# Optimization experiments

Measured on AMD Instinct MI355X. Metric: run time of the kernel, lower is better.

Reference implementation:

```python
"""Hybrid autoregressive decoder trunk of DEPTH post-norm (DeepNorm) layers.

Even layers: stick-breaking attention heads and multi-head latent attention (MLA) heads run as
parallel head groups (one combined input projection, outputs concatenated, one output projection).
Odd layers: short gated convolution mixer y = W_out(B * conv3(C * (W_in x))).
Every layer: macaron pair of half-step SwiGLU FFNs, one before and one after the token mixer.
Each sub-layer: x <- LayerNorm(alpha * x + sublayer(x)), alpha = (2*DEPTH)^(1/4).

Input  x: (BATCH, SEQ, D_MODEL) float32
Output  : (BATCH, SEQ, D_MODEL)
"""
import jax, jax.numpy as jnp
from jax import lax

D_MODEL = 1024
BATCH = 4
SEQ = 8192
DEPTH = 4

Q_BLOCK = 128
SB_HEADS = 8
SB_HEAD_DIM = 64
MLA_HEADS = 8
MLA_NOPE_DIM = 64
MLA_ROPE_DIM = 32
MLA_V_DIM = 64
MLA_Q_RANK = 768
MLA_KV_RANK = 256
ROPE_THETA = 10000.0
CONV_WIDTH = D_MODEL
CONV_K = 3
D_FF = 2816
LN_EPS = 1e-5
RMS_EPS = 1e-6
DEEPNORM_ALPHA = (2 * DEPTH) ** 0.25
DEEPNORM_BETA = (8 * DEPTH) ** -0.25
N_EVEN = (DEPTH + 1) // 2
N_ODD = DEPTH // 2
SB_WIDTH = SB_HEADS * SB_HEAD_DIM
MLA_WIDTH = MLA_HEADS * MLA_V_DIM
MIX_IN_SPLITS = (SB_WIDTH, 2 * SB_WIDTH, 3 * SB_WIDTH,
                 3 * SB_WIDTH + MLA_Q_RANK, 3 * SB_WIDTH + MLA_Q_RANK + MLA_KV_RANK)
MIX_IN_WIDTH = 3 * SB_WIDTH + MLA_Q_RANK + MLA_KV_RANK + MLA_ROPE_DIM


def layer_norm(x, g, b):
    xf = x.astype(jnp.float32)
    mu = jnp.mean(xf, -1, keepdims=True)
    var = jnp.mean(jnp.square(xf - mu), -1, keepdims=True)
    y = (xf - mu) * lax.rsqrt(var + LN_EPS) * g.astype(jnp.float32) + b.astype(jnp.float32)
    return y.astype(x.dtype)


def rms_norm(x, g):
    xf = x.astype(jnp.float32)
    y = xf * lax.rsqrt(jnp.mean(xf * xf, -1, keepdims=True) + RMS_EPS) * g.astype(jnp.float32)
    return y.astype(x.dtype)


def swiglu(x, w_gate, w_up, w_down):
    return (jax.nn.silu(x @ w_gate) * (x @ w_up)) @ w_down


def rope_tables(seq, dtype):
    inv_freq = ROPE_THETA ** (-jnp.arange(0, MLA_ROPE_DIM, 2, dtype=jnp.float32) / MLA_ROPE_DIM)
    ang = jnp.arange(seq, dtype=jnp.float32)[:, None] * inv_freq[None, :]
    return jnp.cos(ang).astype(dtype), jnp.sin(ang).astype(dtype)


def apply_rope(x, cos, sin):
    half = x.shape[-1] // 2
    x1, x2 = x[..., :half], x[..., half:]
    return jnp.concatenate([x1 * cos - x2 * sin, x2 * cos + x1 * sin], axis=-1)


def to_blocks(t):
    b, s = t.shape[:2]
    return t.reshape(b, s // Q_BLOCK, Q_BLOCK, *t.shape[2:]).swapaxes(0, 1)


def from_blocks(t):
    nb, b, qb = t.shape[:3]
    return t.swapaxes(0, 1).reshape(b, nb * qb, *t.shape[3:])


def stick_breaking_attention(q, k, v):
    """q, k, v: (B, S, H, d). Strictly causal stick-breaking attention, no positional encoding.
    A[t,s] = beta[t,s] * prod_{s<j<t} (1 - beta[t,j]), beta = sigmoid(q_t.k_s / sqrt(d))."""
    seq, d = q.shape[1], q.shape[-1]
    scale = d ** -0.5
    key_pos = jnp.arange(seq)

    def one_block(args):
        qb, blk = args
        q_pos = blk * Q_BLOCK + jnp.arange(Q_BLOCK)
        z = jnp.einsum('bqhd,bkhd->bhqk', qb, k, preferred_element_type=jnp.float32) * scale
        past = key_pos[None, :] < q_pos[:, None]
        log_beta = jax.nn.log_sigmoid(z)
        log_not = jnp.where(past, log_beta - z, 0.0)
        later = lax.cumsum(log_not, axis=3, reverse=True) - log_not
        w = jnp.where(past, jnp.exp(log_beta + later), 0.0)
        return jnp.einsum('bhqk,bkhd->bqhd', w.astype(v.dtype), v)

    out = lax.map(one_block, (to_blocks(q), jnp.arange(seq // Q_BLOCK)))
    return from_blocks(out)


def mla_attention(q_nope, q_rope, k_nope, k_rope, v):
    """q_nope, k_nope: (B,S,H,dn); q_rope: (B,S,H,dr); k_rope: (B,S,dr) shared by all heads;
    v: (B,S,H,dv). Causal softmax attention (self included)."""
    seq = q_nope.shape[1]
    scale = (MLA_NOPE_DIM + MLA_ROPE_DIM) ** -0.5
    key_pos = jnp.arange(seq)

    def one_block(args):
        qn, qr, blk = args
        q_pos = blk * Q_BLOCK + jnp.arange(Q_BLOCK)
        s = (jnp.einsum('bqhd,bkhd->bhqk', qn, k_nope, preferred_element_type=jnp.float32)
             + jnp.einsum('bqhr,bkr->bhqk', qr, k_rope, preferred_element_type=jnp.float32)) * scale
        s = jnp.where(key_pos[None, :] <= q_pos[:, None], s, -jnp.inf)
        p = jax.nn.softmax(s, axis=-1)
        return jnp.einsum('bhqk,bkhd->bqhd', p.astype(v.dtype), v)

    out = lax.map(one_block, (to_blocks(q_nope), to_blocks(q_rope), jnp.arange(seq // Q_BLOCK)))
    return from_blocks(out)


def attention_group_mixer(x, w_in, q_norm_g, w_uq, kv_norm_g, w_ukv, w_out, cos, sin):
    """Parallel head groups: stick-breaking (8 heads) | MLA (8 heads). x: (B,S,D)."""
    b, s, _ = x.shape
    q_sb, k_sb, v_sb, c_q, c_kv, k_rope = jnp.split(x @ w_in, MIX_IN_SPLITS, axis=-1)
    sb_shape = (b, s, SB_HEADS, SB_HEAD_DIM)
    out_sb = stick_breaking_attention(q_sb.reshape(sb_shape), k_sb.reshape(sb_shape),
                                      v_sb.reshape(sb_shape)).reshape(b, s, SB_WIDTH)
    q = (rms_norm(c_q, q_norm_g) @ w_uq).reshape(b, s, MLA_HEADS, MLA_NOPE_DIM + MLA_ROPE_DIM)
    q_nope = q[..., :MLA_NOPE_DIM]
    q_rope = apply_rope(q[..., MLA_NOPE_DIM:], cos[:, None, :], sin[:, None, :])
    kv = (rms_norm(c_kv, kv_norm_g) @ w_ukv).reshape(b, s, MLA_HEADS, MLA_NOPE_DIM + MLA_V_DIM)
    k_nope, v = kv[..., :MLA_NOPE_DIM], kv[..., MLA_NOPE_DIM:]
    k_rope = apply_rope(k_rope, cos, sin)
    out_mla = mla_attention(q_nope, q_rope, k_nope, k_rope, v).reshape(b, s, MLA_WIDTH)
    return jnp.concatenate([out_sb, out_mla], axis=-1) @ w_out


def short_conv_mixer(x, w_in, conv_w, w_out):
    """y = W_out(B * conv3(C * h)), [B, C, h] = x W_in; causal depthwise width-3 conv."""
    gate_b, gate_c, h = jnp.split(x @ w_in, 3, axis=-1)
    u = gate_c * h
    conv = lax.conv_general_dilated(
        u, conv_w[:, None, :], window_strides=(1,), padding=[(CONV_K - 1, 0)],
        dimension_numbers=('NWC', 'WIO', 'NWC'), feature_group_count=CONV_WIDTH)
    return (gate_b * conv) @ w_out


def _dense(key, shape, fan_in, scale=1.0):
    return jax.random.normal(key, shape, jnp.float32) * (scale * fan_in ** -0.5)


def setup_inputs(seed: int = 0) -> dict:
    key = jax.random.key(seed)
    ks = jax.random.split(key, 16)
    n = lambda k, shape: jax.random.normal(k, shape, jnp.float32)
    mix_out_in = SB_WIDTH + MLA_WIDTH
    return {
        "x": n(ks[0], (BATCH, SEQ, D_MODEL)),
        "ln_g": 1.0 + 0.02 * n(ks[1], (DEPTH, 3, D_MODEL)),
        "ln_b": 0.02 * n(ks[2], (DEPTH, 3, D_MODEL)),
        "ffn_w_gate": _dense(ks[3], (DEPTH, 2, D_MODEL, D_FF), D_MODEL),
        "ffn_w_up": _dense(ks[4], (DEPTH, 2, D_MODEL, D_FF), D_MODEL),
        "ffn_w_down": _dense(ks[5], (DEPTH, 2, D_FF, D_MODEL), D_FF, DEEPNORM_BETA),
        "mix_w_in": _dense(ks[6], (N_EVEN, D_MODEL, MIX_IN_WIDTH), D_MODEL),
        "mla_q_norm_g": 1.0 + 0.02 * n(ks[7], (N_EVEN, MLA_Q_RANK)),
        "mla_w_uq": _dense(ks[8], (N_EVEN, MLA_Q_RANK, MLA_HEADS * (MLA_NOPE_DIM + MLA_ROPE_DIM)), MLA_Q_RANK),
        "mla_kv_norm_g": 1.0 + 0.02 * n(ks[9], (N_EVEN, MLA_KV_RANK)),
        "mla_w_ukv": _dense(ks[10], (N_EVEN, MLA_KV_RANK, MLA_HEADS * (MLA_NOPE_DIM + MLA_V_DIM)), MLA_KV_RANK),
        "mix_w_out": _dense(ks[11], (N_EVEN, mix_out_in, D_MODEL), mix_out_in, DEEPNORM_BETA),
        "conv_w_in": _dense(ks[12], (N_ODD, D_MODEL, 3 * CONV_WIDTH), D_MODEL),
        "conv_w": _dense(ks[13], (N_ODD, CONV_K, CONV_WIDTH), CONV_K),
        "conv_w_out": _dense(ks[14], (N_ODD, CONV_WIDTH, D_MODEL), CONV_WIDTH, DEEPNORM_BETA),
    }


def reference(x, ln_g, ln_b, ffn_w_gate, ffn_w_up, ffn_w_down, mix_w_in, mla_q_norm_g, mla_w_uq,
              mla_kv_norm_g, mla_w_ukv, mix_w_out, conv_w_in, conv_w, conv_w_out):
    cos, sin = rope_tables(x.shape[1], x.dtype)
    for layer in range(DEPTH):
        j = layer // 2
        f1 = swiglu(x, ffn_w_gate[layer, 0], ffn_w_up[layer, 0], ffn_w_down[layer, 0])
        x = layer_norm(DEEPNORM_ALPHA * x + 0.5 * f1, ln_g[layer, 0], ln_b[layer, 0])
        if layer % 2 == 0:
            m = attention_group_mixer(x, mix_w_in[j], mla_q_norm_g[j], mla_w_uq[j], mla_kv_norm_g[j],
                                      mla_w_ukv[j], mix_w_out[j], cos, sin)
        else:
            m = short_conv_mixer(x, conv_w_in[j], conv_w[j], conv_w_out[j])
        x = layer_norm(DEEPNORM_ALPHA * x + m, ln_g[layer, 1], ln_b[layer, 1])
        f2 = swiglu(x, ffn_w_gate[layer, 1], ffn_w_up[layer, 1], ffn_w_down[layer, 1])
        x = layer_norm(DEEPNORM_ALPHA * x + 0.5 * f2, ln_g[layer, 2], ln_b[layer, 2])
    return x
```

## Files before the change

kernel.hip:

```cpp
#include <hip/hip_runtime.h>
#include <hip/hip_cooperative_groups.h>
#include <cstdio>
#include <cstdint>
#include <cmath>
namespace cg = cooperative_groups;
namespace pg8 {
#define PG8_LAS __attribute__((address_space(3)))
typedef unsigned short bf16_t;
typedef short bf16x8 __attribute__((ext_vector_type(8)));
typedef float f32x4 __attribute__((ext_vector_type(4)));
typedef unsigned u32x4 __attribute__((ext_vector_type(4)));
constexpr int BM = 256, BK = 64, HALF = 128, HTB = HALF * BK * 2  , STAGE_BYTES = 8 * HTB, NXCD = 8, WGM = 8;

__host__ __device__ __forceinline__ int lds_byte(int r, int c) { const int st = (r >> 4) * 2 + (c >> 5), rr = r & 15, cc = c & 31, ob = rr * 64 + cc * 2; return st * 1024 + (ob ^ (((ob >> 9) & 1) << 5)); }
__host__ __device__ __forceinline__ void stage_rc(int b, int& R, int& C) { const int st = b / 1024, sb = b % 1024, swz = sb ^ (((sb >> 9) & 1) << 5); R = (st >> 1) * 16 + swz / 64; C = (st & 1) * 32 + (swz % 64) / 2; }
__host__ __device__ __forceinline__ int perm32(int rho) { const int n = rho >> 4, i = rho & 15; return 8 * (i >> 2) + 4 * n + (i & 3); }

struct Unit { int pm, pn; };
struct Gemm { const bf16_t* A; const bf16_t* Bt; int M, N, K; };

struct StaticOrder {
    int nM, nN, nwg, G, c;
    __host__ __device__ void init(int M, int N, int G_, int c_) { nM = M / BM; nN = N / BM; nwg = nM * nN; G = G_; c = c_; }
    __host__ __device__ bool next(int i, Unit& u) const {
        const long L = (long)i * G + c; if (L >= nwg) return false;
        int wgid = (int)L; { const int q = nwg / NXCD, r = nwg % NXCD, xcd = wgid % NXCD, off = wgid / NXCD; wgid = (xcd < r ? xcd * (q + 1) : r * (q + 1) + (xcd - r) * q) + off; }
        const int nig = WGM * nN, gid = wgid / nig, fm = gid * WGM, gsz = (nM - fm) < WGM ? (nM - fm) : WGM;
        u.pm = fm + ((wgid % nig) % gsz); u.pn = (wgid % nig) / gsz; return true;
    }
    __device__ __forceinline__ void a_ready(const Unit&) const {}
    __device__ __forceinline__ void done(const Unit&) const {}
};

__device__ __forceinline__ unsigned cvt_pk_bf16(float lo, float hi) { unsigned r; asm volatile("v_cvt_pk_bf16_f32 %0, %1, %2" : "=v"(r) : "v"(lo), "v"(hi)); return r; }
typedef unsigned u32x2 __attribute__((ext_vector_type(2)));
__device__ __forceinline__ u32x4 pack8(const f32x4 v0, const f32x4 v1) { u32x4 w; w.x = cvt_pk_bf16(v0[0], v0[1]); w.y = cvt_pk_bf16(v0[2], v0[3]); w.z = cvt_pk_bf16(v1[0], v1[1]); w.w = cvt_pk_bf16(v1[2], v1[3]); return w; }
__device__ __forceinline__ f32x4 shfl32(const f32x4 v) { f32x4 p; p[0] = __shfl_xor(v[0], 32); p[1] = __shfl_xor(v[1], 32); p[2] = __shfl_xor(v[2], 32); p[3] = __shfl_xor(v[3], 32); return p; }
__device__ __forceinline__ f32x4 rope4(const f32x4 v, const float* cosT, const float* sinT, int pos, int fq, int n) {
    const f32x4 p = shfl32(v); const int i0 = (8 * fq + 4 * n) & 15;
    const f32x4 c = *(const f32x4*)(cosT + pos * 16 + i0), s = *(const f32x4*)(sinT + pos * 16 + i0);
    return fq < 2 ? v * c - p * s : v * c + p * s;
}
struct EpiSwiGLU { static constexpr bool PERM = true, AFTER_DRAIN = false; bf16_t* O; int ldc;
    __device__ __forceinline__ void operator()(const f32x4 (&acc)[2][2][4][2], const Unit& u, int wr, int wc, int fr, int fq) const {
        const int row0 = u.pm * BM + wr * 64 + fr, col0 = u.pn * HALF + wc * 32 + 8 * fq;
#pragma unroll
        for (int ai = 0; ai < 2; ++ai)
#pragma unroll
            for (int m = 0; m < 4; ++m) { bf16_t* rowp = O + (size_t)(row0 + ai * HALF + m * 16) * ldc + col0; f32x4 h[2];
#pragma unroll
                for (int n = 0; n < 2; ++n) { const f32x4 g = acc[ai][0][m][n], up = acc[ai][1][m][n];
#pragma unroll
                    for (int e = 0; e < 4; ++e) h[n][e] = g[e] * __builtin_amdgcn_rcpf(1.0f + __builtin_amdgcn_exp2f(-1.4426950408889634f * g[e])) * up[e]; }
                *(u32x4*)rowp = pack8(h[0], h[1]); }
    }
};
struct EpiResid { static constexpr bool PERM = false, AFTER_DRAIN = false; const float* base; float* out; float alpha, s;
    __device__ __forceinline__ void operator()(const f32x4 (&acc)[2][2][4][2], const Unit& u, int wr, int wc, int fr, int fq) const {
        const int row0 = u.pm * BM + wr * 64 + fr, col0 = u.pn * BM + wc * 32 + 4 * fq;
#pragma unroll
        for (int ai = 0; ai < 2; ++ai)
#pragma unroll
            for (int m = 0; m < 4; ++m) { const size_t off = (size_t)(row0 + ai * HALF + m * 16) * 1024 + col0;
#pragma unroll
                for (int bj = 0; bj < 2; ++bj)
#pragma unroll
                    for (int n = 0; n < 2; ++n) { const size_t p = off + bj * HALF + n * 16; const f32x4 bs = *(const f32x4*)(base + p); *(f32x4*)(out + p) = bs * alpha + acc[ai][bj][m][n] * s; }
                asm volatile("" ::: "memory"); }
    }
};
struct EpiMixIn { static constexpr bool PERM = true, AFTER_DRAIN = false;
    bf16_t *sb, *cq, *ckv, *kr; float *ssq_q, *ssq_kv; const float *cosT, *sinT; float qscale;
    __device__ __forceinline__ void operator()(const f32x4 (&acc)[2][2][4][2], const Unit& u, int wr, int wc, int fr, int fq) const {
        const int pn = u.pn, row0 = u.pm * BM + wr * 64 + fr;
        if (pn <= 9) {
            bf16_t* base; int ldc, colt; float sc = 1.f; float* ssq = nullptr;
            if (pn < 6) { base = sb; ldc = 1536; colt = pn * 256; if (pn < 2) sc = qscale; }
            else if (pn < 9) { base = cq; ldc = 768; colt = (pn - 6) * 256; ssq = ssq_q; }
            else { base = ckv; ldc = 256; colt = 0; ssq = ssq_kv; }
            const int col0 = colt + wc * 32 + 8 * fq;
#pragma unroll
            for (int ai = 0; ai < 2; ++ai)
#pragma unroll
                for (int m = 0; m < 4; ++m) { const int r = row0 + ai * HALF + m * 16; bf16_t* rowp = base + (size_t)r * ldc + col0; float ss = 0.f;
#pragma unroll
                    for (int bj = 0; bj < 2; ++bj) { const f32x4 v0 = acc[ai][bj][m][0] * sc, v1 = acc[ai][bj][m][1] * sc;
                        ss += (v0[0] * v0[0] + v0[1] * v0[1]) + (v0[2] * v0[2] + v0[3] * v0[3]) + (v1[0] * v1[0] + v1[1] * v1[1]) + (v1[2] * v1[2] + v1[3] * v1[3]);
                        *(u32x4*)(rowp + bj * HALF) = pack8(v0, v1); }
                    if (ssq) { ss += __shfl_xor(ss, 16); ss += __shfl_xor(ss, 32); if (fq == 0) atomicAdd(ssq + r, ss); } }
        } else if (wc == 0) {
#pragma unroll
            for (int ai = 0; ai < 2; ++ai)
#pragma unroll
                for (int m = 0; m < 4; ++m) { const int r = row0 + ai * HALF + m * 16, pos = r & 8191;
                    const f32x4 v0 = rope4(acc[ai][0][m][0], cosT, sinT, pos, fq, 0), v1 = rope4(acc[ai][0][m][1], cosT, sinT, pos, fq, 1);
                    *(u32x4*)(kr + (size_t)r * 32 + 8 * fq) = pack8(v0, v1); }
        }
    }
};
struct EpiQ { static constexpr bool PERM = true, AFTER_DRAIN = false; bf16_t* Q; const float* ssq; const float *cosT, *sinT; float c2;
    __device__ __forceinline__ void operator()(const f32x4 (&acc)[2][2][4][2], const Unit& u, int wr, int wc, int fr, int fq) const {
        const int row0 = u.pm * BM + wr * 64 + fr, col0 = u.pn * BM + wc * 32 + 8 * fq;
#pragma unroll
        for (int ai = 0; ai < 2; ++ai)
#pragma unroll
            for (int m = 0; m < 4; ++m) { const int r = row0 + ai * HALF + m * 16, pos = r & 8191; const float rs = c2 / sqrtf(ssq[r] * (1.0f / 768.0f) + 1e-6f);
#pragma unroll
                for (int bj = 0; bj < 2; ++bj) { const int G = 8 * u.pn + 4 * bj + wc; f32x4 v0 = acc[ai][bj][m][0] * rs, v1 = acc[ai][bj][m][1] * rs;
                    if (G % 3 == 2) { v0 = rope4(v0, cosT, sinT, pos, fq, 0); v1 = rope4(v1, cosT, sinT, pos, fq, 1); }
                    *(u32x4*)(Q + (size_t)r * 768 + col0 + bj * HALF) = pack8(v0, v1); } }
    }
};
struct EpiKV { static constexpr bool PERM = true, AFTER_DRAIN = false; bf16_t* KV; const float* ssq;
    __device__ __forceinline__ void operator()(const f32x4 (&acc)[2][2][4][2], const Unit& u, int wr, int wc, int fr, int fq) const {
        const int row0 = u.pm * BM + wr * 64 + fr, col0 = u.pn * BM + wc * 32 + 8 * fq;
#pragma unroll
        for (int ai = 0; ai < 2; ++ai)
#pragma unroll
            for (int m = 0; m < 4; ++m) { const int r = row0 + ai * HALF + m * 16; const float rs = 1.0f / sqrtf(ssq[r] * (1.0f / 256.0f) + 1e-6f);
#pragma unroll
                for (int bj = 0; bj < 2; ++bj) *(u32x4*)(KV + (size_t)r * 1024 + col0 + bj * HALF) = pack8(acc[ai][bj][m][0] * rs, acc[ai][bj][m][1] * rs); }
    }
};
struct EpiConvIn { static constexpr bool PERM = true, AFTER_DRAIN = false; bf16_t *U, *GB;
    __device__ __forceinline__ void operator()(const f32x4 (&acc)[2][2][4][2], const Unit& u, int wr, int wc, int fr, int fq) const {
        const int row0 = u.pm * BM + wr * 64 + fr, pn = u.pn;
#pragma unroll
        for (int ai = 0; ai < 2; ++ai)
#pragma unroll
            for (int m = 0; m < 4; ++m) { const size_t r = (size_t)(row0 + ai * HALF + m * 16);
                if (pn < 8) *(u32x4*)(U + r * 1024 + pn * HALF + wc * 32 + 8 * fq) = pack8(acc[ai][0][m][0] * acc[ai][1][m][0], acc[ai][0][m][1] * acc[ai][1][m][1]);
                else {
#pragma unroll
                    for (int bj = 0; bj < 2; ++bj) *(u32x4*)(GB + r * 1024 + (pn - 8) * BM + bj * HALF + wc * 32 + 8 * fq) = pack8(acc[ai][bj][m][0], acc[ai][bj][m][1]); } }
    }
};
template <class Epi, class Sched, bool ALIGN_EPI = false, bool SP2 = false>
__device__ __forceinline__ void gemm_phase(PG8_LAS unsigned char* lds, const Gemm g, const Sched& S, const Epi& E) {
    int tid_l = threadIdx.x; asm volatile("" : "+v"(tid_l)); const int tid = tid_l, wid = __builtin_amdgcn_readfirstlane(tid >> 6), lane = tid & 63, wr = wid >> 2, wc = wid & 3, fr = lane & 15, fq = lane >> 4;
    const int K = g.K, nt = K / BK;
    unsigned voffA[2], voffB[2];
#pragma unroll
    for (int i = 0; i < 2; ++i) { int R, C; stage_rc(tid * 16 + i * 8192, R, C); const int Rb = Epi::PERM ? ((R & ~31) + perm32(R & 31)) : R;
        voffA[i] = (unsigned)(R * K + C) * 2u; voffB[i] = (unsigned)(Rb * K + C) * 2u; }
    const size_t kstep = (size_t)(BK * 2);
    const size_t hstep = (size_t)HALF * K * 2;
    const size_t tstep = 2 * hstep;
    const unsigned ldsw = (unsigned)wid * 1024u;
    const int aoff = lds_byte(wr * 64 + fr, fq * 8), boff = lds_byte(wc * 32 + fr, fq * 8);
#define PG8_SA(b, h) (((b) * 2 + (h)) * HTB)
#define PG8_SB(b, h) ((4 + (b) * 2 + (h)) * HTB)
#define PG8_STAGE(bufoff, gbase, voff) do { _Pragma("unroll") for (int _i = 0; _i < 2; ++_i) \
        __builtin_amdgcn_global_load_lds((const unsigned*)((const char*)(gbase) + (voff)[_i]), (PG8_LAS unsigned*)(lds + (bufoff) + ldsw + _i * 8192), 16, 0, 0); } while (0)
#define PG8_LDA(dst, b, h) do { _Pragma("unroll") for (int m = 0; m < 4; ++m) _Pragma("unroll") for (int k = 0; k < 2; ++k) dst[m][k] = *(const PG8_LAS bf16x8*)(lds + PG8_SA(b, h) + aoff + m * 2048 + k * 1024); } while (0)
#define PG8_LDB(dst, b, h) do { _Pragma("unroll") for (int n = 0; n < 2; ++n) _Pragma("unroll") for (int k = 0; k < 2; ++k) dst[n][k] = *(const PG8_LAS bf16x8*)(lds + PG8_SB(b, h) + boff + n * 2048 + k * 1024); } while (0)
#define PG8_MMA(ai, bj, At, Bt) do { __builtin_amdgcn_s_setprio(1); _Pragma("unroll") for (int m = 0; m < 4; ++m) _Pragma("unroll") for (int n = 0; n < 2; ++n) _Pragma("unroll") for (int k = 0; k < 2; ++k) \
        acc[ai][bj][m][n] = __builtin_amdgcn_mfma_f32_16x16x32_bf16(Bt[n][k], At[m][k], acc[ai][bj][m][n], 0, 0, 0); __builtin_amdgcn_s_setprio(0); } while (0)
#define PG8_WAIT_V(n) asm volatile("s_waitcnt vmcnt(" #n ")" ::: "memory")
#define PG8_WAIT_L(n) asm volatile("s_waitcnt lgkmcnt(" #n ")" ::: "memory")
#define PG8_BAR __builtin_amdgcn_s_barrier()
#define PG8_SCHED __builtin_amdgcn_sched_barrier(0)
    Unit cur, nxt; int ui = 0;
    if (!S.next(0, cur)) return;
    f32x4 acc[2][2][4][2];
#pragma unroll
    for (int a = 0; a < 2; ++a)
#pragma unroll
        for (int b = 0; b < 2; ++b)
#pragma unroll
            for (int m = 0; m < 4; ++m)
#pragma unroll
                for (int n = 0; n < 2; ++n) acc[a][b][m][n] = (f32x4){0.f, 0.f, 0.f, 0.f};
    bf16x8 At[4][2], B0[2][2], B1[2][2];
    const char* cA = (const char*)g.A + (size_t)cur.pm * tstep; const char* cB = (const char*)g.Bt + (size_t)cur.pn * tstep;
    S.a_ready(cur);
    if constexpr (SP2) {
        PG8_STAGE(PG8_SB(0, 0), cB, voffB); PG8_STAGE(PG8_SB(0, 1), cB + hstep, voffB); PG8_STAGE(PG8_SA(0, 0), cA, voffA); PG8_STAGE(PG8_SA(0, 1), cA + hstep, voffA);
        if (wr == 1) PG8_BAR;
        PG8_WAIT_V(2); PG8_BAR;
        PG8_STAGE(PG8_SB(1, 0), cB + kstep, voffB); PG8_STAGE(PG8_SA(1, 0), cA + kstep, voffA); PG8_STAGE(PG8_SB(1, 1), cB + hstep + kstep, voffB);
        PG8_WAIT_V(6); PG8_BAR;
    } else {
        PG8_STAGE(PG8_SB(0, 0), cB, voffB); PG8_STAGE(PG8_SA(0, 0), cA, voffA); PG8_STAGE(PG8_SB(0, 1), cB + hstep, voffB); PG8_STAGE(PG8_SA(0, 1), cA + hstep, voffA);
        if (wr == 1) PG8_BAR;
        PG8_WAIT_V(4); PG8_BAR;
        PG8_STAGE(PG8_SB(1, 0), cB + kstep, voffB); PG8_STAGE(PG8_SA(1, 0), cA + kstep, voffA); PG8_STAGE(PG8_SB(1, 1), cB + hstep + kstep, voffB);
        PG8_WAIT_V(6); PG8_BAR;
    }
    for (;;) {
        const bool has_next = S.next(ui + 1, nxt);
        const char* nA = has_next ? (const char*)g.A + (size_t)nxt.pm * tstep : cA; const char* nB = has_next ? (const char*)g.Bt + (size_t)nxt.pn * tstep : cB;
        for (int t = 0; t < nt; t += 2) {
            const bool last = (t == nt - 2);
            const char* a1 = cA + (size_t)(t + 1) * kstep;
            const char* a2 = last ? nA : cA + (size_t)(t + 2) * kstep; const char* b2 = last ? nB : cB + (size_t)(t + 2) * kstep;
            const char* a3 = a2 + kstep; const char* b3 = b2 + kstep;
            if (last && has_next) S.a_ready(nxt);
            if constexpr (SP2) {
            PG8_LDB(B0, 0, 0); PG8_LDB(B1, 0, 1); PG8_SCHED; PG8_LDA(At, 0, 0); PG8_STAGE(PG8_SA(1, 1), a1 + hstep, voffA);
            PG8_WAIT_V(8); PG8_WAIT_L(0); PG8_BAR; PG8_MMA(0, 0, At, B0); PG8_MMA(0, 1, At, B1); PG8_BAR; PG8_SCHED;
            PG8_LDA(At, 0, 1); PG8_STAGE(PG8_SB(0, 0), b2, voffB); PG8_STAGE(PG8_SB(0, 1), b2 + hstep, voffB); PG8_STAGE(PG8_SA(0, 0), a2, voffA);
            PG8_WAIT_V(8); PG8_WAIT_L(0); PG8_BAR; PG8_MMA(1, 0, At, B0); PG8_MMA(1, 1, At, B1); PG8_BAR; PG8_SCHED;
            PG8_LDB(B0, 1, 0); PG8_LDB(B1, 1, 1); PG8_SCHED; PG8_LDA(At, 1, 0); PG8_STAGE(PG8_SA(0, 1), a2 + hstep, voffA);
            PG8_WAIT_V(8); PG8_WAIT_L(0); PG8_BAR; PG8_MMA(0, 0, At, B0); PG8_MMA(0, 1, At, B1); PG8_BAR; PG8_SCHED;
            PG8_LDA(At, 1, 1); PG8_STAGE(PG8_SB(1, 0), b3, voffB); PG8_STAGE(PG8_SB(1, 1), b3 + hstep, voffB); PG8_STAGE(PG8_SA(1, 0), a3, voffA);
            PG8_WAIT_V(8); PG8_WAIT_L(0); PG8_BAR; PG8_MMA(1, 0, At, B0); PG8_MMA(1, 1, At, B1); PG8_BAR; PG8_SCHED;
            } else {
            PG8_LDB(B0, 0, 0); PG8_SCHED; PG8_LDA(At, 0, 0); PG8_STAGE(PG8_SA(1, 1), a1 + hstep, voffA);
            PG8_WAIT_L(8); PG8_BAR; PG8_WAIT_L(0); PG8_MMA(0, 0, At, B0); PG8_BAR; PG8_SCHED;
            PG8_LDB(B1, 0, 1); PG8_STAGE(PG8_SB(0, 0), b2, voffB);
            PG8_BAR; PG8_WAIT_L(0); PG8_MMA(0, 1, At, B1); PG8_BAR;
            PG8_LDA(At, 0, 1); PG8_STAGE(PG8_SA(0, 0), a2, voffA);
            PG8_BAR; PG8_WAIT_L(0); PG8_MMA(1, 0, At, B0); PG8_BAR; PG8_SCHED;
            PG8_STAGE(PG8_SB(0, 1), b2 + hstep, voffB);
            PG8_WAIT_V(6); PG8_BAR; PG8_MMA(1, 1, At, B1); PG8_BAR;
            PG8_LDB(B0, 1, 0); PG8_SCHED; PG8_LDA(At, 1, 0); PG8_STAGE(PG8_SA(0, 1), a2 + hstep, voffA);
            PG8_WAIT_L(8); PG8_BAR; PG8_WAIT_L(0); PG8_MMA(0, 0, At, B0); PG8_BAR; PG8_SCHED;
            PG8_LDB(B1, 1, 1); PG8_STAGE(PG8_SB(1, 0), b3, voffB);
            PG8_BAR; PG8_WAIT_L(0); PG8_MMA(0, 1, At, B1); PG8_BAR;
            PG8_LDA(At, 1, 1); PG8_STAGE(PG8_SA(1, 0), a3, voffA);
            PG8_BAR; PG8_WAIT_L(0); PG8_MMA(1, 0, At, B0); PG8_BAR; PG8_SCHED;
            PG8_STAGE(PG8_SB(1, 1), b3 + hstep, voffB);
            PG8_WAIT_V(6); PG8_BAR; PG8_MMA(1, 1, At, B1); PG8_BAR;
            }
        }
        if constexpr (ALIGN_EPI) { if (wr == 0) PG8_BAR; }
        if constexpr (!Epi::AFTER_DRAIN) { E(acc, cur, wr, wc, fr, fq); S.done(cur); }
        if (!has_next) break;
#pragma unroll
        for (int a = 0; a < 2; ++a)
#pragma unroll
            for (int b = 0; b < 2; ++b)
#pragma unroll
                for (int m = 0; m < 4; ++m)
#pragma unroll
                    for (int n = 0; n < 2; ++n) acc[a][b][m][n] = (f32x4){0.f, 0.f, 0.f, 0.f};
        cur = nxt; cA = nA; cB = nB; ++ui;
        if constexpr (ALIGN_EPI) { if (wr == 1) PG8_BAR; }
    }
    PG8_WAIT_V(0);
    if constexpr (!ALIGN_EPI) { if (wr == 0) PG8_BAR; }
    PG8_BAR;
    if constexpr (Epi::AFTER_DRAIN) { E.fused(acc, cur, wr, wc, fr, fq, lds, wid, lane); S.done(cur); }
#undef PG8_SA
#undef PG8_SB
#undef PG8_STAGE
#undef PG8_LDA
#undef PG8_LDB
#undef PG8_MMA
#undef PG8_WAIT_V
#undef PG8_WAIT_L
#undef PG8_BAR
#undef PG8_SCHED
}
}
#ifndef PG8_SP2
#define PG8_SP2 true
#endif
#ifndef PG8_ALIGN
#define PG8_ALIGN true
#endif
#define LAS __attribute__((address_space(3)))
typedef unsigned short bf16_t;
typedef short bf16x8 __attribute__((ext_vector_type(8)));
typedef short s16x4 __attribute__((ext_vector_type(4)));
typedef float f32x4 __attribute__((ext_vector_type(4)));
typedef float f32x16 __attribute__((ext_vector_type(16)));
typedef unsigned u32x4 __attribute__((ext_vector_type(4)));
typedef unsigned u32x2 __attribute__((ext_vector_type(2)));
typedef float f32x2_t __attribute__((ext_vector_type(2))); typedef __bf16 bf16x2_t __attribute__((ext_vector_type(2)));
__device__ __forceinline__ unsigned cvtpk(float lo, float hi) { f32x2_t v = {lo, hi}; bf16x2_t b = __builtin_convertvector(v, bf16x2_t); return __builtin_bit_cast(unsigned, b); }
__device__ __forceinline__ s16x4 vtr(const LAS unsigned char* p) { return __builtin_bit_cast(s16x4, __builtin_amdgcn_ds_read_tr16_b64_v4i16((LAS s16x4*)p)); }
__device__ __forceinline__ int crow(int r, int hi) { return (r & 3) + 8 * (r >> 2) + 4 * hi; }
__device__ __forceinline__ bf16x8 packp(const f32x16& p, int b) { u32x4 w; w.x = cvtpk(p[b], p[b + 1]); w.y = cvtpk(p[b + 2], p[b + 3]); w.z = cvtpk(p[b + 4], p[b + 5]); w.w = cvtpk(p[b + 6], p[b + 7]); return __builtin_bit_cast(bf16x8, w); }
__device__ __forceinline__ bf16x8 vfrag(const LAS unsigned char* vp) { const s16x4 lo = vtr(vp), hi = vtr(vp + 512); return (bf16x8){lo[0], lo[1], lo[2], lo[3], hi[0], hi[1], hi[2], hi[3]}; }

constexpr int SEQ = 8192;
constexpr int KP = 208;
constexpr int MLA_KB = 64 * KP, MLA_STAGE = MLA_KB + 8192;

__device__ __forceinline__ void mla_unit(int b, int h, int qb, const bf16_t* Q, const bf16_t* KV, const bf16_t* KR, bf16_t* O, LAS unsigned char* lds) {
    int tid_l = threadIdx.x; asm volatile("" : "+v"(tid_l)); const int tid = tid_l, lane = tid & 63, r = lane & 31, hi = lane >> 5, wid = __builtin_amdgcn_readfirstlane(tid >> 6);
    const size_t rowbase = (size_t)b * SEQ; const int q0 = qb * 256;
    bf16x8 qf[6];
    { const bf16_t* qp = Q + (rowbase + q0 + wid * 32 + r) * 768 + h * 96 + hi * 8;
#pragma unroll
      for (int ks = 0; ks < 6; ++ks) qf[ks] = *(const bf16x8*)(qp + ks * 16); }
    const int NT = 4 * qb + 4;
    const int lrow = tid >> 3, lch = tid & 7;
    const bf16_t* kvsrc = KV + (rowbase + lrow) * 1024 + h * 128 + lch * 8;
    const int kdst = lrow * KP + lch * 16;
    const int vdst = MLA_KB + (lch >> 2) * 4096 + (lrow >> 3) * 512 + (lrow & 7) * 64 + (lch & 3) * 16;
    const int rrow = (tid & 255) >> 2, rch = tid & 3;
    const bf16_t* krsrc = KR + (rowbase + rrow) * 32 + rch * 8;
    const int rdst = rrow * KP + 128 + rch * 16;
    u32x4 kreg, vreg, rreg = {0u, 0u, 0u, 0u};
#define MLA_LOADT(t) do { kreg = *(const u32x4*)(kvsrc + (size_t)(t) * 65536); vreg = *(const u32x4*)(kvsrc + (size_t)(t) * 65536 + 64); if (tid < 256) rreg = *(const u32x4*)(krsrc + (size_t)(t) * 2048); } while (0)
#define MLA_STORET(s) do { *(LAS u32x4*)(lds + (s) * MLA_STAGE + kdst) = kreg; *(LAS u32x4*)(lds + (s) * MLA_STAGE + vdst) = vreg; if (tid < 256) *(LAS u32x4*)(lds + (s) * MLA_STAGE + rdst) = rreg; } while (0)
    MLA_LOADT(0); MLA_STORET(0); __syncthreads();
    float mx = -INFINITY, l = 0.f; f32x16 o0 = {}, o1 = {};
    const int ka = r * KP + hi * 16;
    const int va = MLA_KB + ((lane >> 4) & 1) * 32 + (lane & 3) * 8 + (4 * hi + ((lane & 15) >> 2)) * 64;
    for (int t = 0; t < NT; ++t) {
        const int st = t & 1; const bool more = (t + 1 < NT);
        if (more) MLA_LOADT(t + 1);
        const int jb = t - (NT - 4);
        const bool active = (jb < 0) || (64 * jb <= wid * 32 + 31);
        if (active) {
            const LAS unsigned char* Ks = lds + st * MLA_STAGE;
            f32x16 p0 = {}, p1 = {};
#pragma unroll
            for (int ks = 0; ks < 6; ++ks) {
                const bf16x8 a0 = *(const LAS bf16x8*)(Ks + ka + ks * 32), a1 = *(const LAS bf16x8*)(Ks + ka + 32 * KP + ks * 32);
                p0 = __builtin_amdgcn_mfma_f32_32x32x16_bf16(a0, qf[ks], p0, 0, 0, 0);
                p1 = __builtin_amdgcn_mfma_f32_32x32x16_bf16(a1, qf[ks], p1, 0, 0, 0);
            }
            if (jb >= 0) { const int qrel = wid * 32 + r, kb = 64 * jb + 4 * hi;
#pragma unroll
                for (int i = 0; i < 16; ++i) { const int kv = kb + (i & 3) + 8 * (i >> 2); if (kv > qrel) p0[i] = -INFINITY; if (kv + 32 > qrel) p1[i] = -INFINITY; } }
            float rm = fmaxf(p0[0], p1[0]);
#pragma unroll
            for (int i = 1; i < 16; ++i) rm = fmaxf(rm, fmaxf(p0[i], p1[i]));
            rm = fmaxf(rm, __shfl_xor(rm, 32));
            const float mn = fmaxf(mx, rm), alpha = __builtin_amdgcn_exp2f(mx - mn); mx = mn;
            float sum = 0.f;
#pragma unroll
            for (int i = 0; i < 16; ++i) { p0[i] = __builtin_amdgcn_exp2f(p0[i] - mn); p1[i] = __builtin_amdgcn_exp2f(p1[i] - mn); sum += p0[i] + p1[i]; }
            l = l * alpha + sum;
#pragma unroll
            for (int i = 0; i < 16; ++i) { o0[i] *= alpha; o1[i] *= alpha; }
            const bf16x8 pw0 = packp(p0, 0), pw1 = packp(p0, 8), pw2 = packp(p1, 0), pw3 = packp(p1, 8);
            const LAS unsigned char* vp = Ks + va;
            o0 = __builtin_amdgcn_mfma_f32_32x32x16_bf16(vfrag(vp), pw0, o0, 0, 0, 0);
            o1 = __builtin_amdgcn_mfma_f32_32x32x16_bf16(vfrag(vp + 4096), pw0, o1, 0, 0, 0);
            o0 = __builtin_amdgcn_mfma_f32_32x32x16_bf16(vfrag(vp + 1024), pw1, o0, 0, 0, 0);
            o1 = __builtin_amdgcn_mfma_f32_32x32x16_bf16(vfrag(vp + 4096 + 1024), pw1, o1, 0, 0, 0);
            o0 = __builtin_amdgcn_mfma_f32_32x32x16_bf16(vfrag(vp + 2048), pw2, o0, 0, 0, 0);
            o1 = __builtin_amdgcn_mfma_f32_32x32x16_bf16(vfrag(vp + 4096 + 2048), pw2, o1, 0, 0, 0);
            o0 = __builtin_amdgcn_mfma_f32_32x32x16_bf16(vfrag(vp + 3072), pw3, o0, 0, 0, 0);
            o1 = __builtin_amdgcn_mfma_f32_32x32x16_bf16(vfrag(vp + 4096 + 3072), pw3, o1, 0, 0, 0);
        }
        if (more) MLA_STORET(st ^ 1);
        __syncthreads();
    }
#undef MLA_LOADT
#undef MLA_STORET
    l += __shfl_xor(l, 32);
    const float inv = 1.0f / l;
    bf16_t* op = O + (rowbase + q0 + wid * 32 + r) * 1024 + 512 + h * 64 + 4 * hi;
#pragma unroll
    for (int g = 0; g < 4; ++g) {
        u32x2 w0, w1; w0.x = cvtpk(o0[4 * g] * inv, o0[4 * g + 1] * inv); w0.y = cvtpk(o0[4 * g + 2] * inv, o0[4 * g + 3] * inv);
        w1.x = cvtpk(o1[4 * g] * inv, o1[4 * g + 1] * inv); w1.y = cvtpk(o1[4 * g + 2] * inv, o1[4 * g + 3] * inv);
        *(u32x2*)(op + 8 * g) = w0; *(u32x2*)(op + 32 + 8 * g) = w1;
    }
}

__device__ __forceinline__ void sb_half(f32x16& p, float& carry, int kvb, int hi, int tq, bool diag) {
    float ln[16];
#pragma unroll
    for (int i = 0; i < 16; ++i) { const float y = p[i]; const float sp = fmaxf(y, 0.f) + __builtin_amdgcn_logf(1.0f + __builtin_amdgcn_exp2f(-fabsf(y)));
        float a = -sp, lb = y - sp;
        if (diag) { const bool valid = (kvb + crow(i, hi)) < tq; a = valid ? a : 0.f; lb = valid ? lb : -INFINITY; }
        ln[i] = a; p[i] = lb; }
    float T[4], PT[4];
#pragma unroll
    for (int g = 0; g < 4; ++g) { T[g] = (ln[4 * g] + ln[4 * g + 1]) + (ln[4 * g + 2] + ln[4 * g + 3]); PT[g] = __shfl_xor(T[g], 32); }
    float own[4], pin[5];
    own[3] = 0.f; own[2] = T[3]; own[1] = own[2] + T[2]; own[0] = own[1] + T[1];
    pin[4] = 0.f; pin[3] = PT[3]; pin[2] = pin[3] + PT[2]; pin[1] = pin[2] + PT[1]; pin[0] = pin[1] + PT[0];
#pragma unroll
    for (int g = 0; g < 4; ++g) { const float S = carry + own[g] + (hi == 0 ? pin[g] : pin[g + 1]);
        const float e3 = S, e2 = e3 + ln[4 * g + 3], e1 = e2 + ln[4 * g + 2], e0 = e1 + ln[4 * g + 1];
        p[4 * g + 3] = __builtin_amdgcn_exp2f(p[4 * g + 3] + e3); p[4 * g + 2] = __builtin_amdgcn_exp2f(p[4 * g + 2] + e2);
        p[4 * g + 1] = __builtin_amdgcn_exp2f(p[4 * g + 1] + e1); p[4 * g] = __builtin_amdgcn_exp2f(p[4 * g] + e0); }
    carry += own[0] + T[0] + pin[0];
}
__device__ __forceinline__ void sb_wave(int b, int h, int t0, const bf16_t* SBq, bf16_t* O, LAS unsigned char* Vs, int lane_in) {
    int lane = lane_in; asm volatile("" : "+v"(lane));
    const int r = lane & 31, hi = lane >> 5;
    const size_t rowbase = (size_t)b * SEQ;
    bf16x8 qf[4];
    { const bf16_t* qp = SBq + (rowbase + t0 + r) * 1536 + h * 64 + hi * 8;
#pragma unroll
      for (int ks = 0; ks < 4; ++ks) qf[ks] = *(const bf16x8*)(qp + ks * 16); }
    const bf16_t* Kh = SBq + rowbase * 1536 + 512 + h * 64 + hi * 8;
    const bf16_t* Vh = SBq + rowbase * 1536 + 1024 + h * 64;
    const int va = ((lane >> 4) & 1) * 32 + (lane & 3) * 8 + (4 * hi + ((lane & 15) >> 2)) * 64;
    const int tq = t0 + r, jd = t0 >> 6;
    float R = 0.f; f32x16 o0 = {}, o1 = {};
    for (int j = jd; j >= 0; --j) {
#pragma unroll
        for (int i = 0; i < 8; ++i) { const int row = i * 8 + (lane >> 3), ch = lane & 7;
            const u32x4 v = *(const u32x4*)(Vh + (size_t)(64 * j + row) * 1536 + ch * 8);
            *(LAS u32x4*)(Vs + (ch >> 2) * 4096 + (row >> 3) * 512 + (row & 7) * 64 + (ch & 3) * 16) = v; }
        f32x16 p0 = {}, p1 = {};
#pragma unroll
        for (int ks = 0; ks < 4; ++ks) {
            const bf16x8 a0 = *(const bf16x8*)(Kh + (size_t)(64 * j + r) * 1536 + ks * 16), a1 = *(const bf16x8*)(Kh + (size_t)(64 * j + 32 + r) * 1536 + ks * 16);
            p0 = __builtin_amdgcn_mfma_f32_32x32x16_bf16(a0, qf[ks], p0, 0, 0, 0);
            p1 = __builtin_amdgcn_mfma_f32_32x32x16_bf16(a1, qf[ks], p1, 0, 0, 0);
        }
        const bool diag = (j == jd);
        sb_half(p1, R, 64 * j + 32, hi, tq, diag);
        sb_half(p0, R, 64 * j, hi, tq, diag);
        const bf16x8 pw0 = packp(p0, 0), pw1 = packp(p0, 8), pw2 = packp(p1, 0), pw3 = packp(p1, 8);
        const LAS unsigned char* vp = Vs + va;
        o0 = __builtin_amdgcn_mfma_f32_32x32x16_bf16(vfrag(vp), pw0, o0, 0, 0, 0);
        o1 = __builtin_amdgcn_mfma_f32_32x32x16_bf16(vfrag(vp + 4096), pw0, o1, 0, 0, 0);
        o0 = __builtin_amdgcn_mfma_f32_32x32x16_bf16(vfrag(vp + 1024), pw1, o0, 0, 0, 0);
        o1 = __builtin_amdgcn_mfma_f32_32x32x16_bf16(vfrag(vp + 4096 + 1024), pw1, o1, 0, 0, 0);
        o0 = __builtin_amdgcn_mfma_f32_32x32x16_bf16(vfrag(vp + 2048), pw2, o0, 0, 0, 0);
        o1 = __builtin_amdgcn_mfma_f32_32x32x16_bf16(vfrag(vp + 4096 + 2048), pw2, o1, 0, 0, 0);
        o0 = __builtin_amdgcn_mfma_f32_32x32x16_bf16(vfrag(vp + 3072), pw3, o0, 0, 0, 0);
        o1 = __builtin_amdgcn_mfma_f32_32x32x16_bf16(vfrag(vp + 4096 + 3072), pw3, o1, 0, 0, 0);
        if (__all(R < -32.0f)) break;
    }
    bf16_t* op = O + (rowbase + t0 + r) * 1024 + h * 64 + 4 * hi;
#pragma unroll
    for (int g = 0; g < 4; ++g) {
        u32x2 w0, w1; w0.x = cvtpk(o0[4 * g], o0[4 * g + 1]); w0.y = cvtpk(o0[4 * g + 2], o0[4 * g + 3]);
        w1.x = cvtpk(o1[4 * g], o1[4 * g + 1]); w1.y = cvtpk(o1[4 * g + 2], o1[4 * g + 3]);
        *(u32x2*)(op + 8 * g) = w0; *(u32x2*)(op + 32 + 8 * g) = w1;
    }
}
#define XB_TMO      128
#define XB_XCNT(j)  (256  + 64 * (j))
#define XB_XSUB(j)  (1280 + 64 * (j))
#define XB_XGEN(j)  (2304 + 64 * (j))
#define XB_TOP      3328
#define XB_TOPGEN   3392
#define XCD_BAR_WORDS 3456
#define XB_SPIN_CAP (1u << 18)

__device__ __forceinline__ unsigned xb_ld(unsigned* p)              { return __hip_atomic_load(p, __ATOMIC_RELAXED, __HIP_MEMORY_SCOPE_AGENT); }
__device__ __forceinline__ unsigned xb_add(unsigned* p, unsigned v) { return __hip_atomic_fetch_add(p, v, __ATOMIC_RELAXED, __HIP_MEMORY_SCOPE_AGENT); }
__device__ __forceinline__ unsigned xb_xcc_id() { return (unsigned)__builtin_amdgcn_s_getreg((3 << 11) | 20) & 0xFu; }
#define XB_SPIN(cond, bar) do { unsigned _sp = 0; while (cond) { __builtin_amdgcn_s_sleep(1); \
    if ((++_sp & 255u) == 0u) { if (xb_ld(&(bar)[XB_TMO])) break; if (_sp > XB_SPIN_CAP) { atomicAdd(&(bar)[XB_TMO], 1u); break; } } } } while (0)

struct XcdBarrier {
    unsigned* bar; unsigned x;
    volatile LAS unsigned* st;
};

__device__ __forceinline__ XcdBarrier xcd_barrier_post(unsigned* bar, volatile LAS unsigned* st) {
    XcdBarrier b; b.bar = bar; b.x = xb_xcc_id(); b.st = st;
    if (threadIdx.x == 0) (void)xb_add(&bar[XB_XCNT(b.x)], 1u);
    return b;
}
__device__ __forceinline__ void xcd_barrier_complete(unsigned* bar, unsigned x, unsigned& nloc, unsigned& nx) {
    const unsigned G = gridDim.x * gridDim.y * gridDim.z;
    unsigned sum, cnt, mine, sp = 0u;
    for (;;) {
        sum = 0u; cnt = 0u; mine = 0u;
#pragma unroll
        for (unsigned j = 0; j < 16; ++j) { const unsigned c = xb_ld(&bar[XB_XCNT(j)]); sum += c; cnt += (c > 0u) ? 1u : 0u; mine = (j == x) ? c : mine; }
        if (sum == G) break;
        __builtin_amdgcn_s_sleep(1);
        if ((++sp & 255u) == 0u) { if (xb_ld(&bar[XB_TMO])) break; if (sp > XB_SPIN_CAP) { atomicAdd(&bar[XB_TMO], 1u); break; } }
    }
    nloc = mine > 0u ? mine : 1u; nx = cnt > 0u ? cnt : 1u;
}

__device__ __forceinline__ void xcd_barrier(const XcdBarrier& b) {
    asm volatile("s_waitcnt vmcnt(0)" ::: "memory");
    __syncthreads();
    if (threadIdx.x == 0) {
        unsigned* bar = b.bar;
        __builtin_amdgcn_s_waitcnt(0);
        unsigned nloc = b.st[0], nx = b.st[1];
        if (nloc == 0u) { xcd_barrier_complete(bar, b.x, nloc, nx); b.st[0] = nloc; b.st[1] = nx; }
        const unsigned old = xb_add(&bar[XB_XSUB(b.x)], 1u);
        const unsigned gen = old / nloc;
        if (old + 1u == (gen + 1u) * nloc) {
            __builtin_amdgcn_fence(__ATOMIC_RELEASE, "agent");
            asm volatile("s_waitcnt vmcnt(0)" ::: "memory");
            const unsigned og = xb_add(&bar[XB_TOP], 1u);
            const unsigned tg = og / nx;
            if (og + 1u == (tg + 1u) * nx) xb_add(&bar[XB_TOPGEN], 1u);
            else XB_SPIN(xb_ld(&bar[XB_TOPGEN]) == tg, bar);
            __builtin_amdgcn_fence(__ATOMIC_ACQUIRE, "agent");
            xb_add(&bar[XB_XGEN(b.x)], 1u);
            asm volatile("s_waitcnt vmcnt(0)" ::: "memory");
        } else {
            XB_SPIN(xb_ld(&bar[XB_XGEN(b.x)]) == gen, bar);
            __builtin_amdgcn_fence(__ATOMIC_ACQUIRE, "agent");
            asm volatile("s_waitcnt vmcnt(0)" ::: "memory");
        }
    }
    __syncthreads();
}

constexpr int NWAVES = 8, NTHR = 512;
constexpr int M = 4 * SEQ, D = 1024, DFF = 2816, DEPTH = 4;
constexpr int LDS_BYTES = 147456;
constexpr size_t MiB = 1u << 20;
constexpr size_t WS_BAR = 512 * 1024, WS_BAR_BYTES = 16384; constexpr int MISC_OFF = 131072 + 320;
constexpr size_t WS_SSQ = 0, WS_COS = 1 * MiB, WS_SIN = 1 * MiB + 512 * 1024, WS_W = 2 * MiB, WS_XB = 170 * MiB, WS_H = 234 * MiB, WS_Q = 410 * MiB, WS_END = 458 * MiB;
constexpr size_t W_FFN = 8650752, W_FFN_D = 5767168, W_EVEN = 69206016, W_EVEN_SZ = 4784128, W_UQ = 2883584, W_UKV = 3473408, W_MOUT = 3735552, W_ODD = W_EVEN + 2 * W_EVEN_SZ, W_ODD_SZ = 4194304, W_COUT = 3145728;
constexpr float ALPHA = 1.681792830507429f;
constexpr float LOG2E = 1.4426950408889634f;

__device__ __forceinline__ unsigned f2bf(float f) { unsigned u = __builtin_bit_cast(unsigned, f); return (u + 0x7fffu + ((u >> 16) & 1u)) >> 16; }
__device__ __forceinline__ unsigned pk2(float lo, float hi) { return f2bf(lo) | (f2bf(hi) << 16); }
__device__ __forceinline__ float wave_sum(float v) {
#pragma unroll
    for (int o = 1; o < 64; o <<= 1) v += __shfl_xor(v, o);
    return v;
}
__device__ __forceinline__ void transpose_item(const float* W, int K, int N, bf16_t* WT, int k0, int n0, int drow0, const float* gk, LAS float* scr, int lane) {
#pragma unroll 8
    for (int i = 0; i < 32; ++i) { const int kk = 2 * i + (lane >> 5); float v = W[(size_t)(k0 + kk) * N + n0 + (lane & 31)]; if (gk) v *= gk[k0 + kk]; scr[kk * 33 + (lane & 31)] = v; }
    asm volatile("s_waitcnt lgkmcnt(0)" ::: "memory");
    const int c = lane & 7;
#pragma unroll
    for (int j = 0; j < 4; ++j) { const int n = (lane >> 3) + 8 * j; const LAS float* s = scr + (8 * c) * 33 + n;
        u32x4 o; o.x = pk2(s[0 * 33], s[1 * 33]); o.y = pk2(s[2 * 33], s[3 * 33]); o.z = pk2(s[4 * 33], s[5 * 33]); o.w = pk2(s[6 * 33], s[7 * 33]);
        *(u32x4*)(WT + (size_t)(drow0 + n) * K + k0 + 8 * c) = o; }
    asm volatile("s_waitcnt lgkmcnt(0)" ::: "memory");
}

struct Args { const float* in[15]; float* out; unsigned char* ws; float inv_freq[16]; int pad[2]; };

__global__ void __launch_bounds__(NTHR, 2) mega_fwd(Args a) {
    extern __shared__ __attribute__((aligned(16))) unsigned char lds_raw[];
    LAS unsigned char* lds = (LAS unsigned char*)lds_raw;
    cg::grid_group grid = cg::this_grid();
    const int tid = threadIdx.x, lane = tid & 63, wave = __builtin_amdgcn_readfirstlane(tid >> 6);
    const int G = gridDim.x, bx = blockIdx.x, vcu = (G % 8 == 0) ? (bx % 8) * (G / 8) + bx / 8 : bx;
    const int gw = vcu * NWAVES + wave, NGW = G * NWAVES;
    if (tid < 64) ((LAS unsigned*)(lds + 131072))[tid * 2] = 0u, ((LAS unsigned*)(lds + 131072))[tid * 2 + 1] = 0u;
    __syncthreads();
    XcdBarrier xbar = xcd_barrier_post((unsigned*)(a.ws + WS_BAR), (volatile LAS unsigned*)(lds + MISC_OFF) + 8);
    const float* x_in = a.in[0]; const float* ln_g = a.in[1]; const float* ln_b = a.in[2];
    const float* w_gate = a.in[3]; const float* w_up = a.in[4]; const float* w_down = a.in[5];
    const float* mix_w_in = a.in[6]; const float* q_norm_g = a.in[7]; const float* w_uq = a.in[8]; const float* kv_norm_g = a.in[9]; const float* w_ukv = a.in[10]; const float* mix_w_out = a.in[11];
    const float* conv_w_in = a.in[12]; const float* conv_w = a.in[13]; const float* conv_w_out = a.in[14];
    float* out = a.out; unsigned char* ws = a.ws;
    float* ssq_q = (float*)(ws + WS_SSQ); float* ssq_kv = ssq_q + M;
    float* cosT = (float*)(ws + WS_COS); float* sinT = (float*)(ws + WS_SIN);
    bf16_t* Wc = (bf16_t*)(ws + WS_W); bf16_t* XB = (bf16_t*)(ws + WS_XB); bf16_t* H = (bf16_t*)(ws + WS_H); bf16_t* Qb = (bf16_t*)(ws + WS_Q);
    bf16_t* SBb = H; bf16_t* CQ = H + (size_t)M * 1536; bf16_t* CKV = CQ + (size_t)M * 768; bf16_t* KR = CKV + (size_t)M * 256; bf16_t* AO = CQ; bf16_t* KVb = XB;
    bf16_t* Ub = H; bf16_t* GBb = H + (size_t)M * 1024; bf16_t* CA = XB;

    {
        LAS float* scr = (LAS float*)(lds + wave * 16384);
        constexpr int I_FFN = 1408, I_FFNLF = 3 * I_FFN, I_ALLFFN = 8 * I_FFNLF, I_MIN = 1296, I_UQ = 288, I_UKV = 128, I_MOUT = 512, I_EVEN = I_MIN + I_UQ + I_UKV + I_MOUT, I_CIN = 1536, I_COUT = 512, I_ODD = I_CIN + I_COUT;
        constexpr int NITEMS = I_ALLFFN + 2 * I_EVEN + 2 * I_ODD;
        for (int it = gw; it < NITEMS; it += NGW) {
            if (it < I_ALLFFN) {
                const int lf = it / I_FFNLF, r2 = it % I_FFNLF, which = r2 / I_FFN, item = r2 % I_FFN;
                bf16_t* wb = Wc + (size_t)lf * W_FFN;
                if (which < 2) { const int kb = item / 88, nb = item % 88;
                    transpose_item((which == 0 ? w_gate : w_up) + (size_t)lf * D * DFF, D, DFF, wb, 64 * kb, 32 * nb, 256 * (nb >> 2) + 32 * (nb & 3) + (which ? 128 : 0), nullptr, scr, lane); }
                else { const int kb = item / 32, nb = item % 32;
                    transpose_item(w_down + (size_t)lf * DFF * D, DFF, D, wb + W_FFN_D, 64 * kb, 32 * nb, 32 * nb, nullptr, scr, lane); }
            } else if (it < I_ALLFFN + 2 * I_EVEN) {
                const int r1 = it - I_ALLFFN, j = r1 / I_EVEN; int r2 = r1 % I_EVEN;
                bf16_t* wb = Wc + W_EVEN + (size_t)j * W_EVEN_SZ;
                if (r2 < I_MIN) { const int kb = r2 / 81, nb = r2 % 81; transpose_item(mix_w_in + (size_t)j * D * 2592, D, 2592, wb, 64 * kb, 32 * nb, 32 * nb, nullptr, scr, lane); continue; } r2 -= I_MIN;
                if (r2 < I_UQ) { const int kb = r2 / 24, nb = r2 % 24; transpose_item(w_uq + (size_t)j * 768 * 768, 768, 768, wb + W_UQ, 64 * kb, 32 * nb, 32 * nb, q_norm_g + j * 768, scr, lane); continue; } r2 -= I_UQ;
                if (r2 < I_UKV) { const int kb = r2 / 32, nb = r2 % 32; transpose_item(w_ukv + (size_t)j * 256 * 1024, 256, 1024, wb + W_UKV, 64 * kb, 32 * nb, 32 * nb, kv_norm_g + j * 256, scr, lane); continue; } r2 -= I_UKV;
                { const int kb = r2 / 32, nb = r2 % 32; transpose_item(mix_w_out + (size_t)j * D * D, D, D, wb + W_MOUT, 64 * kb, 32 * nb, 32 * nb, nullptr, scr, lane); }
            } else {
                const int r1 = it - I_ALLFFN - 2 * I_EVEN, j = r1 / I_ODD; int r2 = r1 % I_ODD;
                bf16_t* wb = Wc + W_ODD + (size_t)j * W_ODD_SZ;
                if (r2 < I_CIN) { const int kb = r2 / 96, nb = r2 % 96; int drow;
                    if (nb < 32) drow = 256 * (8 + (nb >> 3)) + 32 * (nb & 7);
                    else { const int c = (nb - 32) & 31; drow = 256 * (c >> 2) + 32 * (c & 3) + (nb >= 64 ? 128 : 0); }
                    transpose_item(conv_w_in + (size_t)j * D * 3072, D, 3072, wb, 64 * kb, 32 * nb, drow, nullptr, scr, lane); }
                else { r2 -= I_CIN; const int kb = r2 / 32, nb = r2 % 32; transpose_item(conv_w_out + (size_t)j * D * D, D, D, wb + W_COUT, 64 * kb, 32 * nb, 32 * nb, nullptr, scr, lane); }
            }
        }
        const int gt = vcu * NTHR + tid, NGT = G * NTHR;
        for (int i = gt; i < SEQ * 16; i += NGT) { const int pos = i >> 4, fi = i & 15; const float ang = (float)pos * a.inv_freq[fi];
            const double rev = (double)ang * 0.15915494309189535; const float fr = (float)(rev - floor(rev));
            cosT[i] = __builtin_amdgcn_cosf(fr); sinT[i] = __builtin_amdgcn_sinf(fr); }
        for (size_t i = gt; i < (size_t)M * D / 8; i += NGT) { const f32x4 v0 = ((const f32x4*)x_in)[2 * i], v1 = ((const f32x4*)x_in)[2 * i + 1];
            u32x4 o; o.x = pk2(v0[0], v0[1]); o.y = pk2(v0[2], v0[3]); o.z = pk2(v1[0], v1[1]); o.w = pk2(v1[2], v1[3]); ((u32x4*)XB)[i] = o; }
    }
    grid.sync();

    for (int l = 0; l < DEPTH; ++l) {
        const int j = l >> 1;
        for (int sub = 0; sub < 3; ++sub) {
            if (sub != 1) {
                const int lf = l * 2 + (sub >> 1);
                const bf16_t* wb = Wc + (size_t)lf * W_FFN;
                { pg8::Gemm g{XB, wb, M, 2 * DFF, D}; pg8::StaticOrder S; S.init(M, 2 * DFF, G, bx); pg8::EpiSwiGLU E{H, DFF};
                  pg8::gemm_phase<pg8::EpiSwiGLU, pg8::StaticOrder, PG8_ALIGN, PG8_SP2>(lds, g, S, E); }
                xcd_barrier(xbar);
                { pg8::Gemm g{H, wb + W_FFN_D, M, D, DFF}; pg8::StaticOrder S; S.init(M, D, G, bx); pg8::EpiResid E{(l == 0 && sub == 0) ? x_in : out, out, ALPHA, 0.5f};
                  pg8::gemm_phase<pg8::EpiResid, pg8::StaticOrder, PG8_ALIGN, PG8_SP2>(lds, g, S, E); }
                xcd_barrier(xbar);
            } else if ((l & 1) == 0) {
                const bf16_t* wb = Wc + W_EVEN + (size_t)j * W_EVEN_SZ;
                { pg8::Gemm g{XB, wb, M, 2816, D}; pg8::StaticOrder S; S.init(M, 2816, G, bx); pg8::EpiMixIn E{SBb, CQ, CKV, KR, ssq_q, ssq_kv, cosT, sinT, 0.125f * LOG2E};
                  pg8::gemm_phase<pg8::EpiMixIn, pg8::StaticOrder, PG8_ALIGN, PG8_SP2>(lds, g, S, E); }
                xcd_barrier(xbar);
                { pg8::Gemm g{CQ, wb + W_UQ, M, 768, 768}; pg8::StaticOrder S; S.init(M, 768, G, bx); pg8::EpiQ E{Qb, ssq_q, cosT, sinT, 0.10206207261596575f * LOG2E};
                  pg8::gemm_phase<pg8::EpiQ, pg8::StaticOrder, PG8_ALIGN, PG8_SP2>(lds, g, S, E); }
                { pg8::Gemm g{CKV, wb + W_UKV, M, 1024, 256}; pg8::StaticOrder S; S.init(M, 1024, G, G - 1 - bx); pg8::EpiKV E{KVb, ssq_kv};
                  pg8::gemm_phase<pg8::EpiKV, pg8::StaticOrder, PG8_ALIGN, PG8_SP2>(lds, g, S, E); }
                xcd_barrier(xbar);
                for (int i = 0; i * G + vcu < 1024; ++i) { const int L = i * G + vcu, bh = (L & 255) >> 3, s = L & 7, rd = L >> 8, qb = rd == 0 ? s : rd == 1 ? 15 - s : rd == 2 ? 16 + s : 31 - s;
                    sb_wave(bh >> 3, bh & 7, qb * 256 + wave * 32, SBb, AO, lds + wave * 8192, lane); }
                __syncthreads();
                for (int i = 0; i * G + vcu < 1024; ++i) { const int L = i * G + vcu, bh = (L & 255) >> 3, s = L & 7, rd = L >> 8, qb = rd == 0 ? s : rd == 1 ? 15 - s : rd == 2 ? 16 + s : 31 - s;
                    mla_unit(bh >> 3, bh & 7, qb, Qb, KVb, KR, AO, lds); }
                xcd_barrier(xbar);
                { pg8::Gemm g{AO, wb + W_MOUT, M, D, D}; pg8::StaticOrder S; S.init(M, D, G, bx); pg8::EpiResid E{out, out, ALPHA, 1.0f};
                  pg8::gemm_phase<pg8::EpiResid, pg8::StaticOrder, PG8_ALIGN, PG8_SP2>(lds, g, S, E); }
                xcd_barrier(xbar);
            } else {
                const bf16_t* wb = Wc + W_ODD + (size_t)j * W_ODD_SZ;
                { pg8::Gemm g{XB, wb, M, 3072, D}; pg8::StaticOrder S; S.init(M, 3072, G, bx); pg8::EpiConvIn E{Ub, GBb};
                  pg8::gemm_phase<pg8::EpiConvIn, pg8::StaticOrder, PG8_ALIGN, PG8_SP2>(lds, g, S, E); }
                xcd_barrier(xbar);
                { int tid_l = tid; asm volatile("" : "+v"(tid_l)); const float* cw = conv_w + (size_t)j * 3 * D; const int gt = vcu * NTHR + tid_l, NGT = G * NTHR;
                  for (int idx = gt; idx < M * 128; idx += NGT) { const int row = idx >> 7, c8 = (idx & 127) * 8, t = row & (SEQ - 1);
                    const u32x4 z4 = {0u, 0u, 0u, 0u};
                    const u32x4 u0 = *(const u32x4*)(Ub + (size_t)row * 1024 + c8), u1 = t >= 1 ? *(const u32x4*)(Ub + (size_t)(row - 1) * 1024 + c8) : z4, u2 = t >= 2 ? *(const u32x4*)(Ub + (size_t)(row - 2) * 1024 + c8) : z4;
                    const u32x4 gb = *(const u32x4*)(GBb + (size_t)row * 1024 + c8);
                    float o[8];
#pragma unroll
                    for (int e = 0; e < 8; ++e) { const int sh = (e & 1) * 16; const unsigned msk = 0xffffu;
                        const float fu0 = __builtin_bit_cast(float, ((u0[e >> 1] >> sh) & msk) << 16), fu1 = __builtin_bit_cast(float, ((u1[e >> 1] >> sh) & msk) << 16), fu2 = __builtin_bit_cast(float, ((u2[e >> 1] >> sh) & msk) << 16), fg = __builtin_bit_cast(float, ((gb[e >> 1] >> sh) & msk) << 16);
                        o[e] = fg * (cw[c8 + e] * fu2 + cw[D + c8 + e] * fu1 + cw[2 * D + c8 + e] * fu0); }
                    u32x4 w; w.x = pk2(o[0], o[1]); w.y = pk2(o[2], o[3]); w.z = pk2(o[4], o[5]); w.w = pk2(o[6], o[7]);
                    *(u32x4*)(CA + (size_t)row * 1024 + c8) = w; } }
                xcd_barrier(xbar);
                { pg8::Gemm g{CA, wb + W_COUT, M, D, D}; pg8::StaticOrder S; S.init(M, D, G, bx); pg8::EpiResid E{out, out, ALPHA, 1.0f};
                  pg8::gemm_phase<pg8::EpiResid, pg8::StaticOrder, PG8_ALIGN, PG8_SP2>(lds, g, S, E); }
                xcd_barrier(xbar);
            }
            { int lane_l = lane; asm volatile("" : "+v"(lane_l)); const int lane = lane_l; const float* gp = ln_g + (size_t)(l * 3 + sub) * D; const float* bp = ln_b + (size_t)(l * 3 + sub) * D;
              f32x4 gv[4], bv[4];
#pragma unroll
              for (int q = 0; q < 4; ++q) { gv[q] = ((const f32x4*)gp)[lane + 64 * q]; bv[q] = ((const f32x4*)bp)[lane + 64 * q]; }
              for (int m = gw; m < M; m += NGW) { f32x4* xr = (f32x4*)(out + (size_t)m * D) + lane; f32x4 v[4]; float s = 0.f;
#pragma unroll
                for (int q = 0; q < 4; ++q) { v[q] = xr[64 * q]; s += (v[q][0] + v[q][1]) + (v[q][2] + v[q][3]); }
                const float mean = wave_sum(s) * (1.0f / D); float s2 = 0.f;
#pragma unroll
                for (int q = 0; q < 4; ++q) { v[q] = v[q] - mean; s2 += (v[q][0] * v[q][0] + v[q][1] * v[q][1]) + (v[q][2] * v[q][2] + v[q][3] * v[q][3]); }
                const float rstd = 1.0f / sqrtf(wave_sum(s2) * (1.0f / D) + 1e-5f);
                u32x2* o8 = (u32x2*)(XB + (size_t)m * D) + lane;
#pragma unroll
                for (int q = 0; q < 4; ++q) { const f32x4 y = v[q] * rstd * gv[q] + bv[q]; xr[64 * q] = y; u32x2 w; w.x = pk2(y[0], y[1]); w.y = pk2(y[2], y[3]); o8[64 * q] = w; }
                if (lane == 0) { ssq_q[m] = 0.f; ssq_kv[m] = 0.f; } } }
            if (!(l == DEPTH - 1 && sub == 2)) xcd_barrier(xbar);
        }
    }
}

extern "C" void kernel_launch(void* const* d_in, const int* in_sizes, int n_in, void* d_out, int out_size, void* d_ws, size_t ws_size, hipStream_t stream) {
    static int grid = 0;
    if (grid == 0) {
        if (n_in != 15 || out_size != M * D || ws_size < WS_END) { fprintf(stderr, "kernel_launch: unexpected problem (n_in %d out %d ws %zu)\n", n_in, out_size, ws_size); grid = -1; return; }
        int dev = 0, cus = 0, per_cu = 0;
        hipGetDevice(&dev); hipDeviceGetAttribute(&cus, hipDeviceAttributeMultiprocessorCount, dev);
        if (hipFuncSetAttribute((const void*)mega_fwd, hipFuncAttributeMaxDynamicSharedMemorySize, LDS_BYTES) != hipSuccess) { fprintf(stderr, "kernel_launch: hipFuncSetAttribute failed\n"); grid = -1; return; }
        if (hipOccupancyMaxActiveBlocksPerMultiprocessor(&per_cu, (const void*)mega_fwd, NTHR, LDS_BYTES) != hipSuccess || per_cu < 1) { fprintf(stderr, "kernel_launch: occupancy query says %d\n", per_cu); per_cu = 1; }
        (void)hipGetLastError();
        grid = cus * 1;
    }
    if (grid < 0) return;
    Args a{};
    for (int i = 0; i < 15; ++i) a.in[i] = (const float*)d_in[i];
    a.out = (float*)d_out; a.ws = (unsigned char*)d_ws;
    for (int i = 0; i < 16; ++i) a.inv_freq[i] = powf(10000.0f, -(float)i / 16.0f);
    (void)hipMemsetAsync((char*)d_ws + WS_BAR, 0, WS_BAR_BYTES, stream);
    void* args[] = {&a};
    hipError_t e = hipLaunchCooperativeKernel((const void*)mega_fwd, dim3(grid), dim3(NTHR), args, LDS_BYTES, stream);
    if (e != hipSuccess) fprintf(stderr, "cooperative launch failed: %s (grid %d)\n", hipGetErrorString(e), grid);
}
```

Measured before the change: 7.731 ms.

## Defer LayerNorm application into residual GEMM accumulator init; tweak MLA softmax and transposes

The LayerNorm pass no longer writes the normalized fp32 residual back. It stores per-row mean and rstd, and the next residual GEMM initialises its accumulators from the raw residual with the LayerNorm applied and pre-scaled by alpha/s. This replaces a separate fp32 read-modify-write of the residual stream in the epilogue. MLA attention switches to a lazy-rescale online softmax that folds the negative max into the MFMA accumulator init and only rescales when the max grows by more than 8. The change also vectorises the weight transpose loads and rematerialises lane and wave ids to reduce register pressure. These changes add loads and arithmetic before the K loop and risk precision drift from the deferred rescaling.

```diff
diff --git a/kernel.hip b/kernel.hip
--- a/kernel.hip
+++ b/kernel.hip
@@ -4,6 +4,7 @@
 #include <cstdint>
 #include <cmath>
 namespace cg = cooperative_groups;
+__device__ __forceinline__ int fresh_lane() { int x; asm volatile("v_mbcnt_lo_u32_b32 %0, -1, 0\n\tv_mbcnt_hi_u32_b32 %0, -1, %0" : "=v"(x)); return x; }
 namespace pg8 {
 #define PG8_LAS __attribute__((address_space(3)))
 typedef unsigned short bf16_t;
@@ -34,6 +35,7 @@
 
 __device__ __forceinline__ unsigned cvt_pk_bf16(float lo, float hi) { unsigned r; asm volatile("v_cvt_pk_bf16_f32 %0, %1, %2" : "=v"(r) : "v"(lo), "v"(hi)); return r; }
 typedef unsigned u32x2 __attribute__((ext_vector_type(2)));
+typedef float f32x2 __attribute__((ext_vector_type(2)));
 __device__ __forceinline__ u32x4 pack8(const f32x4 v0, const f32x4 v1) { u32x4 w; w.x = cvt_pk_bf16(v0[0], v0[1]); w.y = cvt_pk_bf16(v0[2], v0[3]); w.z = cvt_pk_bf16(v1[0], v1[1]); w.w = cvt_pk_bf16(v1[2], v1[3]); return w; }
 __device__ __forceinline__ f32x4 shfl32(const f32x4 v) { f32x4 p; p[0] = __shfl_xor(v[0], 32); p[1] = __shfl_xor(v[1], 32); p[2] = __shfl_xor(v[2], 32); p[3] = __shfl_xor(v[3], 32); return p; }
 __device__ __forceinline__ f32x4 rope4(const f32x4 v, const float* cosT, const float* sinT, int pos, int fq, int n) {
@@ -41,7 +43,7 @@
     const f32x4 c = *(const f32x4*)(cosT + pos * 16 + i0), s = *(const f32x4*)(sinT + pos * 16 + i0);
     return fq < 2 ? v * c - p * s : v * c + p * s;
 }
-struct EpiSwiGLU { static constexpr bool PERM = true, AFTER_DRAIN = false; bf16_t* O; int ldc;
+struct EpiSwiGLU { static constexpr bool PERM = true, AFTER_DRAIN = false, HAS_INIT = false; bf16_t* O; int ldc;
     __device__ __forceinline__ void operator()(const f32x4 (&acc)[2][2][4][2], const Unit& u, int wr, int wc, int fr, int fq) const {
         const int row0 = u.pm * BM + wr * 64 + fr, col0 = u.pn * HALF + wc * 32 + 8 * fq;
 #pragma unroll
@@ -55,7 +57,36 @@
                 *(u32x4*)rowp = pack8(h[0], h[1]); }
     }
 };
-struct EpiResid { static constexpr bool PERM = false, AFTER_DRAIN = false; const float* base; float* out; float alpha, s;
+struct EpiResid { static constexpr bool PERM = false, AFTER_DRAIN = false, HAS_INIT = true; const float* base; float* out; const float* st; const float *g, *b; float s;
+    __device__ __forceinline__ void init(f32x4 (&acc)[2][2][4][2], const Unit& u, int wr, int wc, int fr, int fq) const {
+        const int row0 = u.pm * BM + wr * 64 + fr, col0 = u.pn * BM + wc * 32 + 4 * fq; const float as = 1.681792830507429f / s;
+        const unsigned o0 = ((unsigned)row0 * 1024u + (unsigned)col0) * 4u;
+        f32x4 gv[2][2], bv[2][2]; float mu8[8], rs8[8];
+        if (st) {
+#pragma unroll
+            for (int it = 0; it < 8; ++it) { const int r = row0 + (it >> 2) * HALF + (it & 3) * 16; const f32x2 ms = *(const f32x2*)((const char*)st + (unsigned)r * 8u); mu8[it] = ms[0]; rs8[it] = ms[1]; }
+#pragma unroll
+            for (int bj = 0; bj < 2; ++bj)
+#pragma unroll
+                for (int n = 0; n < 2; ++n) { gv[bj][n] = *(const f32x4*)(g + col0 + bj * HALF + n * 16) * as; bv[bj][n] = *(const f32x4*)(b + col0 + bj * HALF + n * 16) * as; }
+        }
+#pragma unroll
+        for (int ai = 0; ai < 2; ++ai) {
+#pragma unroll
+            for (int m = 0; m < 4; ++m)
+#pragma unroll
+                for (int bj = 0; bj < 2; ++bj)
+#pragma unroll
+                    for (int n = 0; n < 2; ++n) acc[ai][bj][m][n] = *(const f32x4*)((const char*)base + (o0 + (unsigned)((ai * HALF + m * 16) * 4096 + (bj * HALF + n * 16) * 4)));
+#pragma unroll
+            for (int m = 0; m < 4; ++m)
+#pragma unroll
+                for (int bj = 0; bj < 2; ++bj)
+#pragma unroll
+                    for (int n = 0; n < 2; ++n) { if (st) acc[ai][bj][m][n] = (acc[ai][bj][m][n] - mu8[ai * 4 + m]) * rs8[ai * 4 + m] * gv[bj][n] + bv[bj][n]; else acc[ai][bj][m][n] *= as; }
+            asm volatile("" ::: "memory");
+        }
+    }
     __device__ __forceinline__ void operator()(const f32x4 (&acc)[2][2][4][2], const Unit& u, int wr, int wc, int fr, int fq) const {
         const int row0 = u.pm * BM + wr * 64 + fr, col0 = u.pn * BM + wc * 32 + 4 * fq;
 #pragma unroll
@@ -65,11 +96,10 @@
 #pragma unroll
                 for (int bj = 0; bj < 2; ++bj)
 #pragma unroll
-                    for (int n = 0; n < 2; ++n) { const size_t p = off + bj * HALF + n * 16; const f32x4 bs = *(const f32x4*)(base + p); *(f32x4*)(out + p) = bs * alpha + acc[ai][bj][m][n] * s; }
-                asm volatile("" ::: "memory"); }
+                    for (int n = 0; n < 2; ++n) *(f32x4*)(out + off + bj * HALF + n * 16) = acc[ai][bj][m][n] * s; }
     }
 };
-struct EpiMixIn { static constexpr bool PERM = true, AFTER_DRAIN = false;
+struct EpiMixIn { static constexpr bool PERM = true, AFTER_DRAIN = false, HAS_INIT = false;
     bf16_t *sb, *cq, *ckv, *kr; float *ssq_q, *ssq_kv; const float *cosT, *sinT; float qscale;
     __device__ __forceinline__ void operator()(const f32x4 (&acc)[2][2][4][2], const Unit& u, int wr, int wc, int fr, int fq) const {
         const int pn = u.pn, row0 = u.pm * BM + wr * 64 + fr;
@@ -98,7 +128,7 @@
         }
     }
 };
-struct EpiQ { static constexpr bool PERM = true, AFTER_DRAIN = false; bf16_t* Q; const float* ssq; const float *cosT, *sinT; float c2;
+struct EpiQ { static constexpr bool PERM = true, AFTER_DRAIN = false, HAS_INIT = false; bf16_t* Q; const float* ssq; const float *cosT, *sinT; float c2;
     __device__ __forceinline__ void operator()(const f32x4 (&acc)[2][2][4][2], const Unit& u, int wr, int wc, int fr, int fq) const {
         const int row0 = u.pm * BM + wr * 64 + fr, col0 = u.pn * BM + wc * 32 + 8 * fq;
 #pragma unroll
@@ -111,7 +141,7 @@
                     *(u32x4*)(Q + (size_t)r * 768 + col0 + bj * HALF) = pack8(v0, v1); } }
     }
 };
-struct EpiKV { static constexpr bool PERM = true, AFTER_DRAIN = false; bf16_t* KV; const float* ssq;
+struct EpiKV { static constexpr bool PERM = true, AFTER_DRAIN = false, HAS_INIT = false; bf16_t* KV; const float* ssq;
     __device__ __forceinline__ void operator()(const f32x4 (&acc)[2][2][4][2], const Unit& u, int wr, int wc, int fr, int fq) const {
         const int row0 = u.pm * BM + wr * 64 + fr, col0 = u.pn * BM + wc * 32 + 8 * fq;
 #pragma unroll
@@ -122,7 +152,7 @@
                 for (int bj = 0; bj < 2; ++bj) *(u32x4*)(KV + (size_t)r * 1024 + col0 + bj * HALF) = pack8(acc[ai][bj][m][0] * rs, acc[ai][bj][m][1] * rs); }
     }
 };
-struct EpiConvIn { static constexpr bool PERM = true, AFTER_DRAIN = false; bf16_t *U, *GB;
+struct EpiConvIn { static constexpr bool PERM = true, AFTER_DRAIN = false, HAS_INIT = false; bf16_t *U, *GB;
     __device__ __forceinline__ void operator()(const f32x4 (&acc)[2][2][4][2], const Unit& u, int wr, int wc, int fr, int fq) const {
         const int row0 = u.pm * BM + wr * 64 + fr, pn = u.pn;
 #pragma unroll
@@ -136,8 +166,8 @@
     }
 };
 template <class Epi, class Sched, bool ALIGN_EPI = false, bool SP2 = false>
-__device__ __forceinline__ void gemm_phase(PG8_LAS unsigned char* lds, const Gemm g, const Sched& S, const Epi& E) {
-    int tid_l = threadIdx.x; asm volatile("" : "+v"(tid_l)); const int tid = tid_l, wid = __builtin_amdgcn_readfirstlane(tid >> 6), lane = tid & 63, wr = wid >> 2, wc = wid & 3, fr = lane & 15, fq = lane >> 4;
+__device__ __forceinline__ void gemm_phase(PG8_LAS unsigned char* lds, const Gemm g, const Sched& S, const Epi& E, const int wave_s) {
+    const int lane = fresh_lane(), wid = wave_s, tid = wid * 64 + lane, wr = wid >> 2, wc = wid & 3, fr = lane & 15, fq = lane >> 4;
     const int K = g.K, nt = K / BK;
     unsigned voffA[2], voffB[2];
 #pragma unroll
@@ -163,6 +193,7 @@
     Unit cur, nxt; int ui = 0;
     if (!S.next(0, cur)) return;
     f32x4 acc[2][2][4][2];
+    if constexpr (Epi::HAS_INIT) E.init(acc, cur, wr, wc, fr, fq); else {
 #pragma unroll
     for (int a = 0; a < 2; ++a)
 #pragma unroll
@@ -170,7 +201,7 @@
 #pragma unroll
             for (int m = 0; m < 4; ++m)
 #pragma unroll
-                for (int n = 0; n < 2; ++n) acc[a][b][m][n] = (f32x4){0.f, 0.f, 0.f, 0.f};
+                for (int n = 0; n < 2; ++n) acc[a][b][m][n] = (f32x4){0.f, 0.f, 0.f, 0.f}; }
     bf16x8 At[4][2], B0[2][2], B1[2][2];
     const char* cA = (const char*)g.A + (size_t)cur.pm * tstep; const char* cB = (const char*)g.Bt + (size_t)cur.pn * tstep;
     S.a_ready(cur);
@@ -227,6 +258,7 @@
         if constexpr (ALIGN_EPI) { if (wr == 0) PG8_BAR; }
         if constexpr (!Epi::AFTER_DRAIN) { E(acc, cur, wr, wc, fr, fq); S.done(cur); }
         if (!has_next) break;
+        if constexpr (Epi::HAS_INIT) E.init(acc, nxt, wr, wc, fr, fq); else {
 #pragma unroll
         for (int a = 0; a < 2; ++a)
 #pragma unroll
@@ -234,7 +266,7 @@
 #pragma unroll
                 for (int m = 0; m < 4; ++m)
 #pragma unroll
-                    for (int n = 0; n < 2; ++n) acc[a][b][m][n] = (f32x4){0.f, 0.f, 0.f, 0.f};
+                    for (int n = 0; n < 2; ++n) acc[a][b][m][n] = (f32x4){0.f, 0.f, 0.f, 0.f}; }
         cur = nxt; cA = nA; cB = nB; ++ui;
         if constexpr (ALIGN_EPI) { if (wr == 1) PG8_BAR; }
     }
@@ -279,8 +311,8 @@
 constexpr int KP = 208;
 constexpr int MLA_KB = 64 * KP, MLA_STAGE = MLA_KB + 8192;
 
-__device__ __forceinline__ void mla_unit(int b, int h, int qb, const bf16_t* Q, const bf16_t* KV, const bf16_t* KR, bf16_t* O, LAS unsigned char* lds) {
-    int tid_l = threadIdx.x; asm volatile("" : "+v"(tid_l)); const int tid = tid_l, lane = tid & 63, r = lane & 31, hi = lane >> 5, wid = __builtin_amdgcn_readfirstlane(tid >> 6);
+__device__ __forceinline__ void mla_unit(int b, int h, int qb, const bf16_t* Q, const bf16_t* KV, const bf16_t* KR, bf16_t* O, LAS unsigned char* lds, const int wave_s) {
+    const int lane = fresh_lane(), wid = wave_s, tid = wid * 64 + lane, r = lane & 31, hi = lane >> 5;
     const size_t rowbase = (size_t)b * SEQ; const int q0 = qb * 256;
     bf16x8 qf[6];
     { const bf16_t* qp = Q + (rowbase + q0 + wid * 32 + r) * 768 + h * 96 + hi * 8;
@@ -298,7 +330,7 @@
 #define MLA_LOADT(t) do { kreg = *(const u32x4*)(kvsrc + (size_t)(t) * 65536); vreg = *(const u32x4*)(kvsrc + (size_t)(t) * 65536 + 64); if (tid < 256) rreg = *(const u32x4*)(krsrc + (size_t)(t) * 2048); } while (0)
 #define MLA_STORET(s) do { *(LAS u32x4*)(lds + (s) * MLA_STAGE + kdst) = kreg; *(LAS u32x4*)(lds + (s) * MLA_STAGE + vdst) = vreg; if (tid < 256) *(LAS u32x4*)(lds + (s) * MLA_STAGE + rdst) = rreg; } while (0)
     MLA_LOADT(0); MLA_STORET(0); __syncthreads();
-    float mx = -INFINITY, l = 0.f; f32x16 o0 = {}, o1 = {};
+    float mx = 0.f, l = 0.f; f32x16 o0 = {}, o1 = {}, negm = {};
     const int ka = r * KP + hi * 16;
     const int va = MLA_KB + ((lane >> 4) & 1) * 32 + (lane & 3) * 8 + (4 * hi + ((lane & 15) >> 2)) * 64;
     for (int t = 0; t < NT; ++t) {
@@ -308,27 +340,32 @@
         const bool active = (jb < 0) || (64 * jb <= wid * 32 + 31);
         if (active) {
             const LAS unsigned char* Ks = lds + st * MLA_STAGE;
-            f32x16 p0 = {}, p1 = {};
+            f32x16 p0, p1;
 #pragma unroll
             for (int ks = 0; ks < 6; ++ks) {
                 const bf16x8 a0 = *(const LAS bf16x8*)(Ks + ka + ks * 32), a1 = *(const LAS bf16x8*)(Ks + ka + 32 * KP + ks * 32);
-                p0 = __builtin_amdgcn_mfma_f32_32x32x16_bf16(a0, qf[ks], p0, 0, 0, 0);
-                p1 = __builtin_amdgcn_mfma_f32_32x32x16_bf16(a1, qf[ks], p1, 0, 0, 0);
+                p0 = __builtin_amdgcn_mfma_f32_32x32x16_bf16(a0, qf[ks], ks == 0 ? negm : p0, 0, 0, 0);
+                p1 = __builtin_amdgcn_mfma_f32_32x32x16_bf16(a1, qf[ks], ks == 0 ? negm : p1, 0, 0, 0);
             }
             if (jb >= 0) { const int qrel = wid * 32 + r, kb = 64 * jb + 4 * hi;
 #pragma unroll
                 for (int i = 0; i < 16; ++i) { const int kv = kb + (i & 3) + 8 * (i >> 2); if (kv > qrel) p0[i] = -INFINITY; if (kv + 32 > qrel) p1[i] = -INFINITY; } }
-            float rm = fmaxf(p0[0], p1[0]);
-#pragma unroll
-            for (int i = 1; i < 16; ++i) rm = fmaxf(rm, fmaxf(p0[i], p1[i]));
-            rm = fmaxf(rm, __shfl_xor(rm, 32));
-            const float mn = fmaxf(mx, rm), alpha = __builtin_amdgcn_exp2f(mx - mn); mx = mn;
-            float sum = 0.f;
-#pragma unroll
-            for (int i = 0; i < 16; ++i) { p0[i] = __builtin_amdgcn_exp2f(p0[i] - mn); p1[i] = __builtin_amdgcn_exp2f(p1[i] - mn); sum += p0[i] + p1[i]; }
-            l = l * alpha + sum;
-#pragma unroll
-            for (int i = 0; i < 16; ++i) { o0[i] *= alpha; o1[i] *= alpha; }
+            float ra = fmaxf(fmaxf(p0[0], p0[1]), p1[0]), rb = fmaxf(fmaxf(p0[2], p0[3]), p1[1]); ra = fmaxf(fmaxf(ra, p1[2]), p1[3]);
+#pragma unroll
+            for (int i = 4; i < 16; i += 4) { ra = fmaxf(fmaxf(ra, p0[i]), p0[i + 1]); rb = fmaxf(fmaxf(rb, p0[i + 2]), p0[i + 3]); ra = fmaxf(fmaxf(ra, p1[i]), p1[i + 1]); rb = fmaxf(fmaxf(rb, p1[i + 2]), p1[i + 3]); }
+            float rm = fmaxf(ra, rb); rm = fmaxf(rm, __shfl_xor(rm, 32));
+            if (t == 0 || __any(rm > 8.0f)) {
+                const float d = (t == 0) ? rm : fmaxf(rm, 0.f); mx += d;
+#pragma unroll
+                for (int i = 0; i < 16; ++i) { p0[i] -= d; p1[i] -= d; negm[i] = -mx; }
+                const float alpha = __builtin_amdgcn_exp2f(-d); l *= alpha;
+#pragma unroll
+                for (int i = 0; i < 16; ++i) { o0[i] *= alpha; o1[i] *= alpha; }
+            }
+            float sa = 0.f, sb2 = 0.f;
+#pragma unroll
+            for (int i = 0; i < 16; ++i) { p0[i] = __builtin_amdgcn_exp2f(p0[i]); p1[i] = __builtin_amdgcn_exp2f(p1[i]); sa += p0[i]; sb2 += p1[i]; }
+            l += sa + sb2;
             const bf16x8 pw0 = packp(p0, 0), pw1 = packp(p0, 8), pw2 = packp(p1, 0), pw3 = packp(p1, 8);
             const LAS unsigned char* vp = Ks + va;
             o0 = __builtin_amdgcn_mfma_f32_32x32x16_bf16(vfrag(vp), pw0, o0, 0, 0, 0);
@@ -376,8 +413,8 @@
         p[4 * g + 1] = __builtin_amdgcn_exp2f(p[4 * g + 1] + e1); p[4 * g] = __builtin_amdgcn_exp2f(p[4 * g] + e0); }
     carry += own[0] + T[0] + pin[0];
 }
-__device__ __forceinline__ void sb_wave(int b, int h, int t0, const bf16_t* SBq, bf16_t* O, LAS unsigned char* Vs, int lane_in) {
-    int lane = lane_in; asm volatile("" : "+v"(lane));
+__device__ __forceinline__ void sb_wave(int b, int h, int t0, const bf16_t* SBq, bf16_t* O, LAS unsigned char* Vs) {
+    const int lane = fresh_lane();
     const int r = lane & 31, hi = lane >> 5;
     const size_t rowbase = (size_t)b * SEQ;
     bf16x8 qf[4];
@@ -497,6 +534,7 @@
 constexpr int LDS_BYTES = 147456;
 constexpr size_t MiB = 1u << 20;
 constexpr size_t WS_BAR = 512 * 1024, WS_BAR_BYTES = 16384; constexpr int MISC_OFF = 131072 + 320;
+constexpr size_t WS_STAT = 640 * 1024;
 constexpr size_t WS_SSQ = 0, WS_COS = 1 * MiB, WS_SIN = 1 * MiB + 512 * 1024, WS_W = 2 * MiB, WS_XB = 170 * MiB, WS_H = 234 * MiB, WS_Q = 410 * MiB, WS_END = 458 * MiB;
 constexpr size_t W_FFN = 8650752, W_FFN_D = 5767168, W_EVEN = 69206016, W_EVEN_SZ = 4784128, W_UQ = 2883584, W_UKV = 3473408, W_MOUT = 3735552, W_ODD = W_EVEN + 2 * W_EVEN_SZ, W_ODD_SZ = 4194304, W_COUT = 3145728;
 constexpr float ALPHA = 1.681792830507429f;
@@ -510,13 +548,19 @@
     return v;
 }
 __device__ __forceinline__ void transpose_item(const float* W, int K, int N, bf16_t* WT, int k0, int n0, int drow0, const float* gk, LAS float* scr, int lane) {
-#pragma unroll 8
-    for (int i = 0; i < 32; ++i) { const int kk = 2 * i + (lane >> 5); float v = W[(size_t)(k0 + kk) * N + n0 + (lane & 31)]; if (gk) v *= gk[k0 + kk]; scr[kk * 33 + (lane & 31)] = v; }
+    const int c4 = (lane & 7) * 4, kr = lane >> 3;
+    f32x4 v[8]; float gg[8];
+#pragma unroll
+    for (int i = 0; i < 8; ++i) { const int kk = i * 8 + kr; v[i] = *(const f32x4*)(W + (size_t)(k0 + kk) * N + n0 + c4); gg[i] = gk ? gk[k0 + kk] : 1.f; }
+#pragma unroll
+    for (int i = 0; i < 8; ++i) { const int kk = i * 8 + kr; v[i] *= gg[i];
+#pragma unroll
+        for (int e = 0; e < 4; ++e) scr[kk * 33 + c4 + e] = v[i][e]; }
     asm volatile("s_waitcnt lgkmcnt(0)" ::: "memory");
     const int c = lane & 7;
 #pragma unroll
-    for (int j = 0; j < 4; ++j) { const int n = (lane >> 3) + 8 * j; const LAS float* s = scr + (8 * c) * 33 + n;
-        u32x4 o; o.x = pk2(s[0 * 33], s[1 * 33]); o.y = pk2(s[2 * 33], s[3 * 33]); o.z = pk2(s[4 * 33], s[5 * 33]); o.w = pk2(s[6 * 33], s[7 * 33]);
+    for (int j = 0; j < 4; ++j) { const int n = (lane >> 3) + 8 * j; const LAS float* sp = scr + (8 * c) * 33 + n;
+        u32x4 o; o.x = pk2(sp[0 * 33], sp[1 * 33]); o.y = pk2(sp[2 * 33], sp[3 * 33]); o.z = pk2(sp[4 * 33], sp[5 * 33]); o.w = pk2(sp[6 * 33], sp[7 * 33]);
         *(u32x4*)(WT + (size_t)(drow0 + n) * K + k0 + 8 * c) = o; }
     asm volatile("s_waitcnt lgkmcnt(0)" ::: "memory");
 }
@@ -527,17 +571,17 @@
     extern __shared__ __attribute__((aligned(16))) unsigned char lds_raw[];
     LAS unsigned char* lds = (LAS unsigned char*)lds_raw;
     cg::grid_group grid = cg::this_grid();
-    const int tid = threadIdx.x, lane = tid & 63, wave = __builtin_amdgcn_readfirstlane(tid >> 6);
-    const int G = gridDim.x, bx = blockIdx.x, vcu = (G % 8 == 0) ? (bx % 8) * (G / 8) + bx / 8 : bx;
+    const int wave0 = __builtin_amdgcn_readfirstlane(threadIdx.x >> 6), wave = wave0;
+    const int G0 = gridDim.x, bx0 = blockIdx.x, vcu0 = (G0 % 8 == 0) ? (bx0 % 8) * (G0 / 8) + bx0 / 8 : bx0; const int G = G0, bx = bx0, vcu = vcu0;
     const int gw = vcu * NWAVES + wave, NGW = G * NWAVES;
-    if (tid < 64) ((LAS unsigned*)(lds + 131072))[tid * 2] = 0u, ((LAS unsigned*)(lds + 131072))[tid * 2 + 1] = 0u;
+    if (threadIdx.x < 64) ((LAS unsigned*)(lds + 131072))[threadIdx.x * 2] = 0u, ((LAS unsigned*)(lds + 131072))[threadIdx.x * 2 + 1] = 0u;
     __syncthreads();
     XcdBarrier xbar = xcd_barrier_post((unsigned*)(a.ws + WS_BAR), (volatile LAS unsigned*)(lds + MISC_OFF) + 8);
     const float* x_in = a.in[0]; const float* ln_g = a.in[1]; const float* ln_b = a.in[2];
     const float* w_gate = a.in[3]; const float* w_up = a.in[4]; const float* w_down = a.in[5];
     const float* mix_w_in = a.in[6]; const float* q_norm_g = a.in[7]; const float* w_uq = a.in[8]; const float* kv_norm_g = a.in[9]; const float* w_ukv = a.in[10]; const float* mix_w_out = a.in[11];
     const float* conv_w_in = a.in[12]; const float* conv_w = a.in[13]; const float* conv_w_out = a.in[14];
-    float* out = a.out; unsigned char* ws = a.ws;
+    float* const out0 = a.out; unsigned char* const ws0 = a.ws; float* out = out0; unsigned char* ws = ws0;
     float* ssq_q = (float*)(ws + WS_SSQ); float* ssq_kv = ssq_q + M;
     float* cosT = (float*)(ws + WS_COS); float* sinT = (float*)(ws + WS_SIN);
     bf16_t* Wc = (bf16_t*)(ws + WS_W); bf16_t* XB = (bf16_t*)(ws + WS_XB); bf16_t* H = (bf16_t*)(ws + WS_H); bf16_t* Qb = (bf16_t*)(ws + WS_Q);
@@ -545,6 +589,7 @@
     bf16_t* Ub = H; bf16_t* GBb = H + (size_t)M * 1024; bf16_t* CA = XB;
 
     {
+        const int lane = fresh_lane(), tid = wave * 64 + lane;
         LAS float* scr = (LAS float*)(lds + wave * 16384);
         constexpr int I_FFN = 1408, I_FFNLF = 3 * I_FFN, I_ALLFFN = 8 * I_FFNLF, I_MIN = 1296, I_UQ = 288, I_UKV = 128, I_MOUT = 512, I_EVEN = I_MIN + I_UQ + I_UKV + I_MOUT, I_CIN = 1536, I_COUT = 512, I_ODD = I_CIN + I_COUT;
         constexpr int NITEMS = I_ALLFFN + 2 * I_EVEN + 2 * I_ODD;
@@ -585,40 +630,47 @@
     for (int l = 0; l < DEPTH; ++l) {
         const int j = l >> 1;
         for (int sub = 0; sub < 3; ++sub) {
+            int G = G0, bx = bx0, vcu = vcu0, wave = wave0; unsigned char* ws = ws0; float* out = out0;
+            asm volatile("" : "+s"(G), "+s"(bx), "+s"(vcu), "+s"(wave), "+s"(ws), "+s"(out));
+            const int gw = vcu * NWAVES + wave, NGW = G * NWAVES;
+            float* ssq_q = (float*)(ws + WS_SSQ); float* ssq_kv = ssq_q + M; float* cosT = (float*)(ws + WS_COS); float* sinT = (float*)(ws + WS_SIN);
+            bf16_t* Wc = (bf16_t*)(ws + WS_W); bf16_t* XB = (bf16_t*)(ws + WS_XB); bf16_t* H = (bf16_t*)(ws + WS_H); bf16_t* Qb = (bf16_t*)(ws + WS_Q);
+            bf16_t* SBb = H; bf16_t* CQ = H + (size_t)M * 1536; bf16_t* CKV = CQ + (size_t)M * 768; bf16_t* KR = CKV + (size_t)M * 256; bf16_t* AO = CQ; bf16_t* KVb = XB;
+            bf16_t* Ub = H; bf16_t* GBb = H + (size_t)M * 1024; bf16_t* CA = XB;
             if (sub != 1) {
                 const int lf = l * 2 + (sub >> 1);
                 const bf16_t* wb = Wc + (size_t)lf * W_FFN;
                 { pg8::Gemm g{XB, wb, M, 2 * DFF, D}; pg8::StaticOrder S; S.init(M, 2 * DFF, G, bx); pg8::EpiSwiGLU E{H, DFF};
-                  pg8::gemm_phase<pg8::EpiSwiGLU, pg8::StaticOrder, PG8_ALIGN, PG8_SP2>(lds, g, S, E); }
-                xcd_barrier(xbar);
-                { pg8::Gemm g{H, wb + W_FFN_D, M, D, DFF}; pg8::StaticOrder S; S.init(M, D, G, bx); pg8::EpiResid E{(l == 0 && sub == 0) ? x_in : out, out, ALPHA, 0.5f};
-                  pg8::gemm_phase<pg8::EpiResid, pg8::StaticOrder, PG8_ALIGN, PG8_SP2>(lds, g, S, E); }
+                  pg8::gemm_phase<pg8::EpiSwiGLU, pg8::StaticOrder, PG8_ALIGN, PG8_SP2>(lds, g, S, E, wave); }
+                xcd_barrier(xbar);
+                { pg8::Gemm g{H, wb + W_FFN_D, M, D, DFF}; pg8::StaticOrder S; S.init(M, D, G, bx); pg8::EpiResid E{(l == 0 && sub == 0) ? x_in : out, out, (l == 0 && sub == 0) ? nullptr : (const float*)(ws + WS_STAT), ln_g + (size_t)(l * 3 + sub - 1) * D, ln_b + (size_t)(l * 3 + sub - 1) * D, 0.5f};
+                  pg8::gemm_phase<pg8::EpiResid, pg8::StaticOrder, PG8_ALIGN, PG8_SP2>(lds, g, S, E, wave); }
                 xcd_barrier(xbar);
             } else if ((l & 1) == 0) {
                 const bf16_t* wb = Wc + W_EVEN + (size_t)j * W_EVEN_SZ;
                 { pg8::Gemm g{XB, wb, M, 2816, D}; pg8::StaticOrder S; S.init(M, 2816, G, bx); pg8::EpiMixIn E{SBb, CQ, CKV, KR, ssq_q, ssq_kv, cosT, sinT, 0.125f * LOG2E};
-                  pg8::gemm_phase<pg8::EpiMixIn, pg8::StaticOrder, PG8_ALIGN, PG8_SP2>(lds, g, S, E); }
+                  pg8::gemm_phase<pg8::EpiMixIn, pg8::StaticOrder, PG8_ALIGN, PG8_SP2>(lds, g, S, E, wave); }
                 xcd_barrier(xbar);
                 { pg8::Gemm g{CQ, wb + W_UQ, M, 768, 768}; pg8::StaticOrder S; S.init(M, 768, G, bx); pg8::EpiQ E{Qb, ssq_q, cosT, sinT, 0.10206207261596575f * LOG2E};
-                  pg8::gemm_phase<pg8::EpiQ, pg8::StaticOrder, PG8_ALIGN, PG8_SP2>(lds, g, S, E); }
+                  pg8::gemm_phase<pg8::EpiQ, pg8::StaticOrder, PG8_ALIGN, PG8_SP2>(lds, g, S, E, wave); }
                 { pg8::Gemm g{CKV, wb + W_UKV, M, 1024, 256}; pg8::StaticOrder S; S.init(M, 1024, G, G - 1 - bx); pg8::EpiKV E{KVb, ssq_kv};
-                  pg8::gemm_phase<pg8::EpiKV, pg8::StaticOrder, PG8_ALIGN, PG8_SP2>(lds, g, S, E); }
+                  pg8::gemm_phase<pg8::EpiKV, pg8::StaticOrder, PG8_ALIGN, PG8_SP2>(lds, g, S, E, wave); }
                 xcd_barrier(xbar);
                 for (int i = 0; i * G + vcu < 1024; ++i) { const int L = i * G + vcu, bh = (L & 255) >> 3, s = L & 7, rd = L >> 8, qb = rd == 0 ? s : rd == 1 ? 15 - s : rd == 2 ? 16 + s : 31 - s;
-                    sb_wave(bh >> 3, bh & 7, qb * 256 + wave * 32, SBb, AO, lds + wave * 8192, lane); }
+                    sb_wave(bh >> 3, bh & 7, qb * 256 + wave * 32, SBb, AO, lds + wave * 8192); }
                 __syncthreads();
                 for (int i = 0; i * G + vcu < 1024; ++i) { const int L = i * G + vcu, bh = (L & 255) >> 3, s = L & 7, rd = L >> 8, qb = rd == 0 ? s : rd == 1 ? 15 - s : rd == 2 ? 16 + s : 31 - s;
-                    mla_unit(bh >> 3, bh & 7, qb, Qb, KVb, KR, AO, lds); }
-                xcd_barrier(xbar);
-                { pg8::Gemm g{AO, wb + W_MOUT, M, D, D}; pg8::StaticOrder S; S.init(M, D, G, bx); pg8::EpiResid E{out, out, ALPHA, 1.0f};
-                  pg8::gemm_phase<pg8::EpiResid, pg8::StaticOrder, PG8_ALIGN, PG8_SP2>(lds, g, S, E); }
+                    mla_unit(bh >> 3, bh & 7, qb, Qb, KVb, KR, AO, lds, wave); }
+                xcd_barrier(xbar);
+                { pg8::Gemm g{AO, wb + W_MOUT, M, D, D}; pg8::StaticOrder S; S.init(M, D, G, bx); pg8::EpiResid E{out, out, (const float*)(ws + WS_STAT), ln_g + (size_t)(l * 3 + sub - 1) * D, ln_b + (size_t)(l * 3 + sub - 1) * D, 1.0f};
+                  pg8::gemm_phase<pg8::EpiResid, pg8::StaticOrder, PG8_ALIGN, PG8_SP2>(lds, g, S, E, wave); }
                 xcd_barrier(xbar);
             } else {
                 const bf16_t* wb = Wc + W_ODD + (size_t)j * W_ODD_SZ;
                 { pg8::Gemm g{XB, wb, M, 3072, D}; pg8::StaticOrder S; S.init(M, 3072, G, bx); pg8::EpiConvIn E{Ub, GBb};
-                  pg8::gemm_phase<pg8::EpiConvIn, pg8::StaticOrder, PG8_ALIGN, PG8_SP2>(lds, g, S, E); }
-                xcd_barrier(xbar);
-                { int tid_l = tid; asm volatile("" : "+v"(tid_l)); const float* cw = conv_w + (size_t)j * 3 * D; const int gt = vcu * NTHR + tid_l, NGT = G * NTHR;
+                  pg8::gemm_phase<pg8::EpiConvIn, pg8::StaticOrder, PG8_ALIGN, PG8_SP2>(lds, g, S, E, wave); }
+                xcd_barrier(xbar);
+                { const float* cw = conv_w + (size_t)j * 3 * D; const int gt = vcu * NTHR + wave * 64 + fresh_lane(), NGT = G * NTHR;
                   for (int idx = gt; idx < M * 128; idx += NGT) { const int row = idx >> 7, c8 = (idx & 127) * 8, t = row & (SEQ - 1);
                     const u32x4 z4 = {0u, 0u, 0u, 0u};
                     const u32x4 u0 = *(const u32x4*)(Ub + (size_t)row * 1024 + c8), u1 = t >= 1 ? *(const u32x4*)(Ub + (size_t)(row - 1) * 1024 + c8) : z4, u2 = t >= 2 ? *(const u32x4*)(Ub + (size_t)(row - 2) * 1024 + c8) : z4;
@@ -631,11 +683,12 @@
                     u32x4 w; w.x = pk2(o[0], o[1]); w.y = pk2(o[2], o[3]); w.z = pk2(o[4], o[5]); w.w = pk2(o[6], o[7]);
                     *(u32x4*)(CA + (size_t)row * 1024 + c8) = w; } }
                 xcd_barrier(xbar);
-                { pg8::Gemm g{CA, wb + W_COUT, M, D, D}; pg8::StaticOrder S; S.init(M, D, G, bx); pg8::EpiResid E{out, out, ALPHA, 1.0f};
-                  pg8::gemm_phase<pg8::EpiResid, pg8::StaticOrder, PG8_ALIGN, PG8_SP2>(lds, g, S, E); }
+                { pg8::Gemm g{CA, wb + W_COUT, M, D, D}; pg8::StaticOrder S; S.init(M, D, G, bx); pg8::EpiResid E{out, out, (const float*)(ws + WS_STAT), ln_g + (size_t)(l * 3 + sub - 1) * D, ln_b + (size_t)(l * 3 + sub - 1) * D, 1.0f};
+                  pg8::gemm_phase<pg8::EpiResid, pg8::StaticOrder, PG8_ALIGN, PG8_SP2>(lds, g, S, E, wave); }
                 xcd_barrier(xbar);
             }
-            { int lane_l = lane; asm volatile("" : "+v"(lane_l)); const int lane = lane_l; const float* gp = ln_g + (size_t)(l * 3 + sub) * D; const float* bp = ln_b + (size_t)(l * 3 + sub) * D;
+            { const int lane = fresh_lane(); const float* gp = ln_g + (size_t)(l * 3 + sub) * D; const float* bp = ln_b + (size_t)(l * 3 + sub) * D;
+              const bool last = (l == DEPTH - 1 && sub == 2); float* stt = (float*)(ws + WS_STAT);
               f32x4 gv[4], bv[4];
 #pragma unroll
               for (int q = 0; q < 4; ++q) { gv[q] = ((const f32x4*)gp)[lane + 64 * q]; bv[q] = ((const f32x4*)bp)[lane + 64 * q]; }
@@ -648,8 +701,8 @@
                 const float rstd = 1.0f / sqrtf(wave_sum(s2) * (1.0f / D) + 1e-5f);
                 u32x2* o8 = (u32x2*)(XB + (size_t)m * D) + lane;
 #pragma unroll
-                for (int q = 0; q < 4; ++q) { const f32x4 y = v[q] * rstd * gv[q] + bv[q]; xr[64 * q] = y; u32x2 w; w.x = pk2(y[0], y[1]); w.y = pk2(y[2], y[3]); o8[64 * q] = w; }
-                if (lane == 0) { ssq_q[m] = 0.f; ssq_kv[m] = 0.f; } } }
+                for (int q = 0; q < 4; ++q) { const f32x4 y = v[q] * rstd * gv[q] + bv[q]; if (last) xr[64 * q] = y; u32x2 w; w.x = pk2(y[0], y[1]); w.y = pk2(y[2], y[3]); o8[64 * q] = w; }
+                if (lane == 0) { ssq_q[m] = 0.f; ssq_kv[m] = 0.f; stt[2 * m] = mean; stt[2 * m + 1] = rstd; } } }
             if (!(l == DEPTH - 1 && sub == 2)) xcd_barrier(xbar);
         }
     }
```

Result: faster. 7.521 ms (-2.7%).
